# Optimization experiments

Measured on AMD Instinct MI355X. Metric: run time of the kernel, lower is better.

The kernel has to match this reference:

```python
"""One inference step (DEPTH layers) of a hybrid autoregressive decoder with parallel head groups.

Each layer: adaLN-modulated sandwich-normed token-mixing sub-layer, then an adaLN-modulated sandwich-normed SwiGLU FFN.
The token-mixing sub-layer has ONE combined input projection (D_MODEL -> 2048 columns) partitioned among four mixers,
each owning a 256-wide head group (4 heads / channel groups of 64):
  A conformer conv module: GLU -> causal depthwise conv (31) -> LayerNorm over channels -> swish
  B multi-scale causal pooling: trailing means over 2/4/8/16 positions minus token, per-group linear, per-channel scale
  C chunked spatial gating (gMLP): u * (tril(W_s) LN(v) + b) within 128-position chunks, one W_s per head
  D short gated conv (LFM2): B * conv3(C * h)
Head-group outputs are concatenated (1024) into ONE output projection.

Inputs:  x_prompt (BATCH, SEQ, D_MODEL), x_sample (DEC_BATCH, DEC_SEQ, D_MODEL),
         c_prompt (BATCH, D_MODEL), c_sample (DEC_BATCH, D_MODEL),
         state_conv_a (DEPTH, DEC_BATCH, 30, 256)  last 30 GLU-output rows of mixer A,
         state_pool_b (DEPTH, DEC_BATCH, 15, 256)  last 15 pooling-input rows of mixer B,
         state_conv_d (DEPTH, DEC_BATCH, 2, 256)   last 2 rows of C*h of mixer D, then weights.
Returns (y_prompt (BATCH, SEQ, D_MODEL), y_sample (DEC_BATCH, DEC_SEQ, D_MODEL),
         new_conv_a_prompt (DEPTH, BATCH, 30, 256), new_pool_b_prompt (DEPTH, BATCH, 15, 256),
         new_conv_d_prompt (DEPTH, BATCH, 2, 256),
         new_conv_a_sample (DEPTH, DEC_BATCH, 30, 256), new_pool_b_sample (DEPTH, DEC_BATCH, 15, 256),
         new_conv_d_sample (DEPTH, DEC_BATCH, 2, 256),
         new_gmlp_v_sample (DEPTH, DEC_BATCH, DEC_SEQ, 256)  normalised v rows of the newly opened chunk).
"""
import jax, jax.numpy as jnp
from jax import lax
import numpy as np

D_MODEL = 1024
BATCH = 8
SEQ = 2048
DEPTH = 2
DEC_BATCH = 128
DEC_SEQ = 1

D_MIX = D_MODEL
N_MIXERS = 4
GROUP_W = D_MIX // N_MIXERS
HEADS_PER_MIXER = 4
IN_WIDTH = 8 * GROUP_W
CONV_A_WIDTH = 31
CONV_D_WIDTH = 3
POOL_WINDOWS = (2, 4, 8, 16)
POOL_BUF = max(POOL_WINDOWS) - 1
CHUNK = 128
D_FF = -(-8 * D_MODEL // (3 * 256)) * 256
N_MOD = 6
RMS_EPS = 1e-6
LN_EPS = 1e-5


def rmsnorm(x, g):
    xf = x.astype(jnp.float32)
    y = xf * lax.rsqrt(jnp.mean(xf * xf, axis=-1, keepdims=True) + RMS_EPS)
    return (y * g.astype(jnp.float32)).astype(x.dtype)


def layernorm(x, g, b):
    xf = x.astype(jnp.float32)
    mu = jnp.mean(xf, axis=-1, keepdims=True)
    var = jnp.mean(jnp.square(xf - mu), axis=-1, keepdims=True)
    y = (xf - mu) * lax.rsqrt(var + LN_EPS)
    return (y * g.astype(jnp.float32) + b.astype(jnp.float32)).astype(x.dtype)


def causal_depthwise(z_ext, w):
    c = z_ext.shape[-1]
    return lax.conv_general_dilated(z_ext, w[:, None, :].astype(z_ext.dtype), (1,), 'VALID',
                                    dimension_numbers=('NWC', 'WIO', 'NWC'),
                                    feature_group_count=c)


def multiscale_pool(z_ext, n_prev, w_lin, scale):
    bsz, length, c = z_ext.shape
    t_new = length - n_prev
    gc = c // len(POOL_WINDOWS)
    zf = z_ext.astype(jnp.float32)
    csum = jnp.concatenate([jnp.zeros((bsz, 1, c), jnp.float32), jnp.cumsum(zf, axis=1)], axis=1)
    j = np.arange(n_prev, length)
    outs = []
    for g, w in enumerate(POOL_WINDOWS):
        s_g = csum[..., g * gc:(g + 1) * gc]
        start = np.maximum(j + 1 - w, 0)
        cnt = jnp.asarray((j + 1 - start).astype(np.float32))
        mean = (jnp.take(s_g, j + 1, axis=1) - jnp.take(s_g, start, axis=1)) / cnt[None, :, None]
        outs.append(mean - zf[:, n_prev:, g * gc:(g + 1) * gc])
    d = jnp.stack(outs, axis=2).astype(z_ext.dtype)
    y = jnp.einsum('btgc,gcd->btgd', d, w_lin).reshape(bsz, t_new, c)
    return y * scale


def spatial_gating(v, w_s, b_s):
    bsz, t, c = v.shape
    nc = -(-t // CHUNK)
    vp = jnp.pad(v, ((0, 0), (0, nc * CHUNK - t), (0, 0)))
    vp = vp.reshape(bsz, nc, CHUNK, HEADS_PER_MIXER, c // HEADS_PER_MIXER)
    mask = np.tril(np.ones((CHUNK, CHUNK), dtype=bool))
    wm = jnp.where(mask[None], w_s, jnp.zeros_like(w_s))
    out = jnp.einsum('hij,bnjhc->bnihc', wm, vp) + b_s.T[None, None, :, :, None]
    return out.reshape(bsz, nc * CHUNK, c)[:, :t]


def token_mixer(h, buf_a, buf_b, buf_d, p):
    proj = h @ p['w_in']
    a_val, a_gate, b_in, c_u, c_v, d_b, d_c, d_h = jnp.split(proj, 8, axis=-1)
    za = a_val * jax.nn.sigmoid(a_gate)
    za_ext = jnp.concatenate([buf_a, za], axis=1)
    ya = causal_depthwise(za_ext, p['conv_a_w']) + p['conv_a_b']
    ya = jax.nn.silu(layernorm(ya, p['ln_a_g'], p['ln_a_b']))
    zb_ext = jnp.concatenate([buf_b, b_in], axis=1)
    yb = multiscale_pool(zb_ext, buf_b.shape[1], p['pool_w'], p['pool_scale'])
    vn = layernorm(c_v, p['ln_c_g'], p['ln_c_b'])
    yc = c_u * spatial_gating(vn, p['sgu_w'], p['sgu_b'])
    zd_ext = jnp.concatenate([buf_d, d_c * d_h], axis=1)
    yd = d_b * causal_depthwise(zd_ext, p['conv_d_w'])
    out = jnp.concatenate([ya, yb, yc, yd], axis=-1) @ p['w_out']
    return (out, za_ext[:, -(CONV_A_WIDTH - 1):], zb_ext[:, -POOL_BUF:],
            zd_ext[:, -(CONV_D_WIDTH - 1):], vn)


def decoder_layer(x, c, buf_a, buf_b, buf_d, p):
    mod = (jax.nn.silu(c) @ p['w_ada'] + p['b_ada'])[:, None, :]
    sh1, sc1, gt1, sh2, sc2, gt2 = jnp.split(mod, N_MOD, axis=-1)
    h = rmsnorm(x, p['g_pre_mix']) * (1 + sc1) + sh1
    m, na, nb, nd, vn = token_mixer(h, buf_a, buf_b, buf_d, p)
    x = x + gt1 * rmsnorm(m, p['g_post_mix'])
    h = rmsnorm(x, p['g_pre_ffn']) * (1 + sc2) + sh2
    f = (jax.nn.silu(h @ p['w_gate']) * (h @ p['w_up'])) @ p['w_down']
    x = x + gt2 * rmsnorm(f, p['g_post_ffn'])
    return x, na, nb, nd, vn


def setup_inputs(seed: int = 0) -> dict:
    key = jax.random.key(seed)
    ks = jax.random.split(key, 32)
    nrm = jax.random.normal
    f32 = jnp.float32
    L, D, G = DEPTH, D_MODEL, GROUP_W
    def gain(k, shape):
        return 1.0 + 0.05 * nrm(k, shape, f32)
    return {
        'x_prompt': nrm(ks[0], (BATCH, SEQ, D), f32),
        'x_sample': nrm(ks[1], (DEC_BATCH, DEC_SEQ, D), f32),
        'c_prompt': nrm(ks[2], (BATCH, D), f32),
        'c_sample': nrm(ks[3], (DEC_BATCH, D), f32),
        'state_conv_a': 0.5 * nrm(ks[4], (L, DEC_BATCH, CONV_A_WIDTH - 1, G), f32),
        'state_pool_b': nrm(ks[5], (L, DEC_BATCH, POOL_BUF, G), f32),
        'state_conv_d': 0.5 * nrm(ks[6], (L, DEC_BATCH, CONV_D_WIDTH - 1, G), f32),
        'w_ada': nrm(ks[7], (L, D, N_MOD * D), f32) * D ** -0.5,
        'b_ada': 0.01 * nrm(ks[8], (L, N_MOD * D), f32),
        'g_pre_mix': gain(ks[9], (L, D)),
        'g_post_mix': gain(ks[10], (L, D)),
        'w_in': nrm(ks[11], (L, D, IN_WIDTH), f32) * D ** -0.5,
        'conv_a_w': nrm(ks[12], (L, CONV_A_WIDTH, G), f32) * CONV_A_WIDTH ** -0.5,
        'conv_a_b': 0.02 * nrm(ks[13], (L, G), f32),
        'ln_a_g': gain(ks[14], (L, G)),
        'ln_a_b': 0.02 * nrm(ks[15], (L, G), f32),
        'pool_w': nrm(ks[16], (L, len(POOL_WINDOWS), G // len(POOL_WINDOWS), G // len(POOL_WINDOWS)), f32) * (G // len(POOL_WINDOWS)) ** -0.5,
        'pool_scale': gain(ks[17], (L, G)),
        'ln_c_g': gain(ks[18], (L, G)),
        'ln_c_b': 0.02 * nrm(ks[19], (L, G), f32),
        'sgu_w': nrm(ks[20], (L, HEADS_PER_MIXER, CHUNK, CHUNK), f32) * CHUNK ** -0.5,
        'sgu_b': 1.0 + 0.1 * nrm(ks[21], (L, HEADS_PER_MIXER, CHUNK), f32),
        'conv_d_w': nrm(ks[22], (L, CONV_D_WIDTH, G), f32) * CONV_D_WIDTH ** -0.5,
        'w_out': nrm(ks[23], (L, D_MIX, D), f32) * D_MIX ** -0.5,
        'g_pre_ffn': gain(ks[24], (L, D)),
        'g_post_ffn': gain(ks[25], (L, D)),
        'w_gate': nrm(ks[26], (L, D, D_FF), f32) * D ** -0.5,
        'w_up': nrm(ks[27], (L, D, D_FF), f32) * D ** -0.5,
        'w_down': nrm(ks[28], (L, D_FF, D), f32) * D_FF ** -0.5,
    }


def reference(x_prompt, x_sample, c_prompt, c_sample, state_conv_a, state_pool_b, state_conv_d,
              w_ada, b_ada, g_pre_mix, g_post_mix, w_in, conv_a_w, conv_a_b, ln_a_g, ln_a_b,
              pool_w, pool_scale, ln_c_g, ln_c_b, sgu_w, sgu_b, conv_d_w, w_out,
              g_pre_ffn, g_post_ffn, w_gate, w_up, w_down):
    bp, dt = x_prompt.shape[0], x_prompt.dtype
    buf_a_p = jnp.zeros((bp, CONV_A_WIDTH - 1, GROUP_W), dt)
    buf_b_p = jnp.zeros((bp, 0, GROUP_W), dt)
    buf_d_p = jnp.zeros((bp, CONV_D_WIDTH - 1, GROUP_W), dt)
    xp, xs = x_prompt, x_sample
    na_p, nb_p, nd_p, na_s, nb_s, nd_s, nv_s = [], [], [], [], [], [], []
    for l in range(DEPTH):
        p = {'w_ada': w_ada[l], 'b_ada': b_ada[l], 'g_pre_mix': g_pre_mix[l], 'g_post_mix': g_post_mix[l],
             'w_in': w_in[l], 'conv_a_w': conv_a_w[l], 'conv_a_b': conv_a_b[l], 'ln_a_g': ln_a_g[l],
             'ln_a_b': ln_a_b[l], 'pool_w': pool_w[l], 'pool_scale': pool_scale[l], 'ln_c_g': ln_c_g[l],
             'ln_c_b': ln_c_b[l], 'sgu_w': sgu_w[l], 'sgu_b': sgu_b[l], 'conv_d_w': conv_d_w[l],
             'w_out': w_out[l], 'g_pre_ffn': g_pre_ffn[l], 'g_post_ffn': g_post_ffn[l],
             'w_gate': w_gate[l], 'w_up': w_up[l], 'w_down': w_down[l]}
        xp, a_p, b_p, d_p, _ = decoder_layer(xp, c_prompt, buf_a_p, buf_b_p, buf_d_p, p)
        xs, a_s, b_s, d_s, v_s = decoder_layer(xs, c_sample, state_conv_a[l], state_pool_b[l],
                                               state_conv_d[l], p)
        na_p.append(a_p); nb_p.append(b_p); nd_p.append(d_p)
        na_s.append(a_s); nb_s.append(b_s); nd_s.append(d_s); nv_s.append(v_s)
    return (xp, xs,
            jnp.stack(na_p), jnp.stack(nb_p), jnp.stack(nd_p),
            jnp.stack(na_s), jnp.stack(nb_s), jnp.stack(nd_s), jnp.stack(nv_s))
```

## Files before the change

### kernel.hip

```cpp
#include <hip/hip_runtime.h>
#include <hip/hip_cooperative_groups.h>
#include <cstdio>
#include <cstdint>
namespace cg = cooperative_groups;
namespace pg8 {
#define PG8_LAS __attribute__((address_space(3)))
typedef unsigned short bf16_t;
typedef short bf16x8 __attribute__((ext_vector_type(8)));
typedef float f32x4 __attribute__((ext_vector_type(4)));
typedef unsigned u32x4 __attribute__((ext_vector_type(4)));
constexpr int BM = 256, BK = 64, HALF = 128, HTB = HALF * BK * 2  , STAGE_BYTES = 8 * HTB, NXCD = 8, WGM = 8;

__host__ __device__ __forceinline__ int lds_byte(int r, int c) { const int st = (r >> 4) * 2 + (c >> 5), rr = r & 15, cc = c & 31, ob = rr * 64 + cc * 2; return st * 1024 + (ob ^ (((ob >> 9) & 1) << 5)); }
__host__ __device__ __forceinline__ void stage_rc(int b, int& R, int& C) { const int st = b / 1024, sb = b % 1024, swz = sb ^ (((sb >> 9) & 1) << 5); R = (st >> 1) * 16 + swz / 64; C = (st & 1) * 32 + (swz % 64) / 2; }
__host__ __device__ __forceinline__ int perm32(int rho) { const int n = rho >> 4, i = rho & 15; return 8 * (i >> 2) + 4 * n + (i & 3); }

struct Unit { int pm, pn; };
struct Gemm { const bf16_t* A; const bf16_t* Bt; int M, N, K; };

struct StaticOrder {
    int nM, nN, nwg, G, c;
    __host__ __device__ void init(int M, int N, int G_, int c_) { nM = M / BM; nN = N / BM; nwg = nM * nN; G = G_; c = c_; }
    __host__ __device__ bool next(int i, Unit& u) const {
        const long L = (long)i * G + c; if (L >= nwg) return false;
        int wgid = (int)L; { const int q = nwg / NXCD, r = nwg % NXCD, xcd = wgid % NXCD, off = wgid / NXCD; wgid = (xcd < r ? xcd * (q + 1) : r * (q + 1) + (xcd - r) * q) + off; }
        const int nig = WGM * nN, gid = wgid / nig, fm = gid * WGM, gsz = (nM - fm) < WGM ? (nM - fm) : WGM;
        u.pm = fm + ((wgid % nig) % gsz); u.pn = (wgid % nig) / gsz; return true;
    }
    __device__ __forceinline__ void a_ready(const Unit&) const {}
    __device__ __forceinline__ void done(const Unit&) const {}
};
__device__ __forceinline__ unsigned cvt_pk_bf16(float lo, float hi) { unsigned r; asm volatile("v_cvt_pk_bf16_f32 %0, %1, %2" : "=v"(r) : "v"(lo), "v"(hi)); return r; }
template <class Epi, class Sched, bool ALIGN_EPI = false, bool SP2 = false>
__device__ __forceinline__ void gemm_phase(PG8_LAS unsigned char* lds, const Gemm g, const Sched& S, const Epi& E) {
    int tid_ = threadIdx.x; asm volatile("" : "+v"(tid_)); const int tid = tid_, wid = __builtin_amdgcn_readfirstlane(tid >> 6), lane = tid & 63, wr = wid >> 2, wc = wid & 3, fr = lane & 15, fq = lane >> 4;
    const int K = g.K, nt = K / BK;
    unsigned voffA[2], voffB[2];
#pragma unroll
    for (int i = 0; i < 2; ++i) { int R, C; stage_rc(tid * 16 + i * 8192, R, C); const int Rb = Epi::PERM ? ((R & ~31) + perm32(R & 31)) : R;
        voffA[i] = (unsigned)(R * K + C) * 2u; voffB[i] = (unsigned)(Rb * K + C) * 2u; }
    const size_t kstep = (size_t)(BK * 2);
    const size_t hstep = (size_t)HALF * K * 2;
    const size_t tstep = 2 * hstep;
    const unsigned ldsw = (unsigned)wid * 1024u;
    const int aoff = lds_byte(wr * 64 + fr, fq * 8), boff = lds_byte(wc * 32 + fr, fq * 8);
#define PG8_SA(b, h) (((b) * 2 + (h)) * HTB)
#define PG8_SB(b, h) ((4 + (b) * 2 + (h)) * HTB)
#define PG8_STAGE(bufoff, gbase, voff) do { _Pragma("unroll") for (int _i = 0; _i < 2; ++_i) \
        __builtin_amdgcn_global_load_lds((const unsigned*)((const char*)(gbase) + (voff)[_i]), (PG8_LAS unsigned*)(lds + (bufoff) + ldsw + _i * 8192), 16, 0, 0); } while (0)
#define PG8_LDA(dst, b, h) do { _Pragma("unroll") for (int m = 0; m < 4; ++m) _Pragma("unroll") for (int k = 0; k < 2; ++k) dst[m][k] = *(const PG8_LAS bf16x8*)(lds + PG8_SA(b, h) + aoff + m * 2048 + k * 1024); } while (0)
#define PG8_LDB(dst, b, h) do { _Pragma("unroll") for (int n = 0; n < 2; ++n) _Pragma("unroll") for (int k = 0; k < 2; ++k) dst[n][k] = *(const PG8_LAS bf16x8*)(lds + PG8_SB(b, h) + boff + n * 2048 + k * 1024); } while (0)
#define PG8_MMA(ai, bj, At, Bt) do { __builtin_amdgcn_s_setprio(1); _Pragma("unroll") for (int m = 0; m < 4; ++m) _Pragma("unroll") for (int n = 0; n < 2; ++n) _Pragma("unroll") for (int k = 0; k < 2; ++k) \
        acc[ai][bj][m][n] = __builtin_amdgcn_mfma_f32_16x16x32_bf16(Bt[n][k], At[m][k], acc[ai][bj][m][n], 0, 0, 0); __builtin_amdgcn_s_setprio(0); } while (0)
#define PG8_WAIT_V(n) asm volatile("s_waitcnt vmcnt(" #n ")" ::: "memory")
#define PG8_WAIT_L(n) asm volatile("s_waitcnt lgkmcnt(" #n ")" ::: "memory")
#define PG8_BAR __builtin_amdgcn_s_barrier()
#define PG8_SCHED __builtin_amdgcn_sched_barrier(0)
    Unit cur, nxt; int ui = 0;
    if (!S.next(0, cur)) return;
    f32x4 acc[2][2][4][2];
#pragma unroll
    for (int a = 0; a < 2; ++a)
#pragma unroll
        for (int b = 0; b < 2; ++b)
#pragma unroll
            for (int m = 0; m < 4; ++m)
#pragma unroll
                for (int n = 0; n < 2; ++n) acc[a][b][m][n] = (f32x4){0.f, 0.f, 0.f, 0.f};
    bf16x8 At[4][2], B0[2][2], B1[2][2];
    const char* cA = (const char*)g.A + (size_t)cur.pm * tstep; const char* cB = (const char*)g.Bt + (size_t)cur.pn * tstep;
    S.a_ready(cur);
    if constexpr (SP2) {
        PG8_STAGE(PG8_SB(0, 0), cB, voffB); PG8_STAGE(PG8_SB(0, 1), cB + hstep, voffB); PG8_STAGE(PG8_SA(0, 0), cA, voffA); PG8_STAGE(PG8_SA(0, 1), cA + hstep, voffA);
        if (wr == 1) PG8_BAR;
        PG8_WAIT_V(2); PG8_BAR;
        PG8_STAGE(PG8_SB(1, 0), cB + kstep, voffB); PG8_STAGE(PG8_SA(1, 0), cA + kstep, voffA); PG8_STAGE(PG8_SB(1, 1), cB + hstep + kstep, voffB);
        PG8_WAIT_V(6); PG8_BAR;
    } else {
        PG8_STAGE(PG8_SB(0, 0), cB, voffB); PG8_STAGE(PG8_SA(0, 0), cA, voffA); PG8_STAGE(PG8_SB(0, 1), cB + hstep, voffB); PG8_STAGE(PG8_SA(0, 1), cA + hstep, voffA);
        if (wr == 1) PG8_BAR;
        PG8_WAIT_V(4); PG8_BAR;
        PG8_STAGE(PG8_SB(1, 0), cB + kstep, voffB); PG8_STAGE(PG8_SA(1, 0), cA + kstep, voffA); PG8_STAGE(PG8_SB(1, 1), cB + hstep + kstep, voffB);
        PG8_WAIT_V(6); PG8_BAR;
    }
    for (;;) {
        const bool has_next = S.next(ui + 1, nxt);
        const char* nA = has_next ? (const char*)g.A + (size_t)nxt.pm * tstep : cA; const char* nB = has_next ? (const char*)g.Bt + (size_t)nxt.pn * tstep : cB;
        for (int t = 0; t < nt; t += 2) {
            const bool last = (t == nt - 2);
            const char* a1 = cA + (size_t)(t + 1) * kstep;
            const char* a2 = last ? nA : cA + (size_t)(t + 2) * kstep; const char* b2 = last ? nB : cB + (size_t)(t + 2) * kstep;
            const char* a3 = a2 + kstep; const char* b3 = b2 + kstep;
            if (last && has_next) S.a_ready(nxt);
            if constexpr (SP2) {
            PG8_LDB(B0, 0, 0); PG8_LDB(B1, 0, 1); PG8_SCHED; PG8_LDA(At, 0, 0); PG8_STAGE(PG8_SA(1, 1), a1 + hstep, voffA);
            PG8_WAIT_V(8); PG8_WAIT_L(0); PG8_BAR; PG8_MMA(0, 0, At, B0); PG8_MMA(0, 1, At, B1); PG8_BAR; PG8_SCHED;
            PG8_LDA(At, 0, 1); PG8_STAGE(PG8_SB(0, 0), b2, voffB); PG8_STAGE(PG8_SB(0, 1), b2 + hstep, voffB); PG8_STAGE(PG8_SA(0, 0), a2, voffA);
            PG8_WAIT_V(8); PG8_WAIT_L(0); PG8_BAR; PG8_MMA(1, 0, At, B0); PG8_MMA(1, 1, At, B1); PG8_BAR; PG8_SCHED;
            PG8_LDB(B0, 1, 0); PG8_LDB(B1, 1, 1); PG8_SCHED; PG8_LDA(At, 1, 0); PG8_STAGE(PG8_SA(0, 1), a2 + hstep, voffA);
            PG8_WAIT_V(8); PG8_WAIT_L(0); PG8_BAR; PG8_MMA(0, 0, At, B0); PG8_MMA(0, 1, At, B1); PG8_BAR; PG8_SCHED;
            PG8_LDA(At, 1, 1); PG8_STAGE(PG8_SB(1, 0), b3, voffB); PG8_STAGE(PG8_SB(1, 1), b3 + hstep, voffB); PG8_STAGE(PG8_SA(1, 0), a3, voffA);
            PG8_WAIT_V(8); PG8_WAIT_L(0); PG8_BAR; PG8_MMA(1, 0, At, B0); PG8_MMA(1, 1, At, B1); PG8_BAR; PG8_SCHED;
            } else {
            PG8_LDB(B0, 0, 0); PG8_SCHED; PG8_LDA(At, 0, 0); PG8_STAGE(PG8_SA(1, 1), a1 + hstep, voffA);
            PG8_WAIT_L(8); PG8_BAR; PG8_WAIT_L(0); PG8_MMA(0, 0, At, B0); PG8_BAR; PG8_SCHED;
            PG8_LDB(B1, 0, 1); PG8_STAGE(PG8_SB(0, 0), b2, voffB);
            PG8_BAR; PG8_WAIT_L(0); PG8_MMA(0, 1, At, B1); PG8_BAR;
            PG8_LDA(At, 0, 1); PG8_STAGE(PG8_SA(0, 0), a2, voffA);
            PG8_BAR; PG8_WAIT_L(0); PG8_MMA(1, 0, At, B0); PG8_BAR; PG8_SCHED;
            PG8_STAGE(PG8_SB(0, 1), b2 + hstep, voffB);
            PG8_WAIT_V(6); PG8_BAR; PG8_MMA(1, 1, At, B1); PG8_BAR;
            PG8_LDB(B0, 1, 0); PG8_SCHED; PG8_LDA(At, 1, 0); PG8_STAGE(PG8_SA(0, 1), a2 + hstep, voffA);
            PG8_WAIT_L(8); PG8_BAR; PG8_WAIT_L(0); PG8_MMA(0, 0, At, B0); PG8_BAR; PG8_SCHED;
            PG8_LDB(B1, 1, 1); PG8_STAGE(PG8_SB(1, 0), b3, voffB);
            PG8_BAR; PG8_WAIT_L(0); PG8_MMA(0, 1, At, B1); PG8_BAR;
            PG8_LDA(At, 1, 1); PG8_STAGE(PG8_SA(1, 0), a3, voffA);
            PG8_BAR; PG8_WAIT_L(0); PG8_MMA(1, 0, At, B0); PG8_BAR; PG8_SCHED;
            PG8_STAGE(PG8_SB(1, 1), b3 + hstep, voffB);
            PG8_WAIT_V(6); PG8_BAR; PG8_MMA(1, 1, At, B1); PG8_BAR;
            }
        }
        if constexpr (ALIGN_EPI) { if (wr == 0) PG8_BAR; }
        if constexpr (!Epi::AFTER_DRAIN) { E(acc, cur, wr, wc, fr, fq); S.done(cur); }
        if (!has_next) break;
#pragma unroll
        for (int a = 0; a < 2; ++a)
#pragma unroll
            for (int b = 0; b < 2; ++b)
#pragma unroll
                for (int m = 0; m < 4; ++m)
#pragma unroll
                    for (int n = 0; n < 2; ++n) acc[a][b][m][n] = (f32x4){0.f, 0.f, 0.f, 0.f};
        cur = nxt; cA = nA; cB = nB; ++ui;
        if constexpr (ALIGN_EPI) { if (wr == 1) PG8_BAR; }
    }
    PG8_WAIT_V(0);
    if constexpr (!ALIGN_EPI) { if (wr == 0) PG8_BAR; }
    PG8_BAR;
    if constexpr (Epi::AFTER_DRAIN) { E.fused(acc, cur, wr, wc, fr, fq, lds, wid, lane); S.done(cur); }
#undef PG8_SA
#undef PG8_SB
#undef PG8_STAGE
#undef PG8_LDA
#undef PG8_LDB
#undef PG8_MMA
#undef PG8_WAIT_V
#undef PG8_WAIT_L
#undef PG8_BAR
#undef PG8_SCHED
}
}
#define LAS __attribute__((address_space(3)))
#define XB_TMO      128
#define XB_XCNT(j)  (256  + 64 * (j))
#define XB_XSUB(j)  (1280 + 64 * (j))
#define XB_XGEN(j)  (2304 + 64 * (j))
#define XB_TOP      3328
#define XB_TOPGEN   3392
#define XCD_BAR_WORDS 3456
#define XB_SPIN_CAP (1u << 18)

__device__ __forceinline__ unsigned xb_ld(unsigned* p)              { return __hip_atomic_load(p, __ATOMIC_RELAXED, __HIP_MEMORY_SCOPE_AGENT); }
__device__ __forceinline__ unsigned xb_add(unsigned* p, unsigned v) { return __hip_atomic_fetch_add(p, v, __ATOMIC_RELAXED, __HIP_MEMORY_SCOPE_AGENT); }
__device__ __forceinline__ unsigned xb_xcc_id() { return (unsigned)__builtin_amdgcn_s_getreg((3 << 11) | 20) & 0xFu; }
#define XB_SPIN(cond, bar) do { unsigned _sp = 0; while (cond) { __builtin_amdgcn_s_sleep(1); \
    if ((++_sp & 255u) == 0u) { if (xb_ld(&(bar)[XB_TMO])) break; if (_sp > XB_SPIN_CAP) { atomicAdd(&(bar)[XB_TMO], 1u); break; } } } } while (0)

struct XcdBarrier {
    unsigned* bar; unsigned x;
    volatile LAS unsigned* st;
};

__device__ __forceinline__ XcdBarrier xcd_barrier_post(unsigned* bar, volatile LAS unsigned* st) {
    XcdBarrier b; b.bar = bar; b.x = xb_xcc_id(); b.st = st;
    if (threadIdx.x == 0) (void)xb_add(&bar[XB_XCNT(b.x)], 1u);
    return b;
}
__device__ __forceinline__ void xcd_barrier_complete(unsigned* bar, unsigned x, unsigned& nloc, unsigned& nx) {
    const unsigned G = gridDim.x * gridDim.y * gridDim.z;
    unsigned sum, cnt, mine, sp = 0u;
    for (;;) {
        sum = 0u; cnt = 0u; mine = 0u;
#pragma unroll
        for (unsigned j = 0; j < 16; ++j) { const unsigned c = xb_ld(&bar[XB_XCNT(j)]); sum += c; cnt += (c > 0u) ? 1u : 0u; mine = (j == x) ? c : mine; }
        if (sum == G) break;
        __builtin_amdgcn_s_sleep(1);
        if ((++sp & 255u) == 0u) { if (xb_ld(&bar[XB_TMO])) break; if (sp > XB_SPIN_CAP) { atomicAdd(&bar[XB_TMO], 1u); break; } }
    }
    nloc = mine > 0u ? mine : 1u; nx = cnt > 0u ? cnt : 1u;
}

__device__ __forceinline__ void xcd_barrier(const XcdBarrier& b) {
    asm volatile("s_waitcnt vmcnt(0)" ::: "memory");
    __syncthreads();
    if (threadIdx.x == 0) {
        unsigned* bar = b.bar;
        __builtin_amdgcn_s_waitcnt(0);
        unsigned nloc = b.st[0], nx = b.st[1];
        if (nloc == 0u) { xcd_barrier_complete(bar, b.x, nloc, nx); b.st[0] = nloc; b.st[1] = nx; }
        const unsigned old = xb_add(&bar[XB_XSUB(b.x)], 1u);
        const unsigned gen = old / nloc;
        if (old + 1u == (gen + 1u) * nloc) {
            __builtin_amdgcn_fence(__ATOMIC_RELEASE, "agent");
            asm volatile("s_waitcnt vmcnt(0)" ::: "memory");
            const unsigned og = xb_add(&bar[XB_TOP], 1u);
            const unsigned tg = og / nx;
            if (og + 1u == (tg + 1u) * nx) xb_add(&bar[XB_TOPGEN], 1u);
            else XB_SPIN(xb_ld(&bar[XB_TOPGEN]) == tg, bar);
            __builtin_amdgcn_fence(__ATOMIC_ACQUIRE, "agent");
            xb_add(&bar[XB_XGEN(b.x)], 1u);
            asm volatile("s_waitcnt vmcnt(0)" ::: "memory");
        } else {
            XB_SPIN(xb_ld(&bar[XB_XGEN(b.x)]) == gen, bar);
            __builtin_amdgcn_fence(__ATOMIC_ACQUIRE, "agent");
            asm volatile("s_waitcnt vmcnt(0)" ::: "memory");
        }
    }
    __syncthreads();
}
#ifndef GEMM_MASK
#define GEMM_MASK 15
#endif
#ifndef REP_GEMM
#define REP_GEMM 1
#endif
#ifndef REP_MIX
#define REP_MIX 1
#endif
#ifndef REP_P0
#define REP_P0 1
#endif
#ifndef REP_NORM
#define REP_NORM 1
#endif
#ifndef REP_SYNC
#define REP_SYNC 1
#endif
#ifndef REP_SMALL
#define REP_SMALL 1
#endif

namespace mk {
using pg8::bf16_t; using pg8::bf16x8; using pg8::f32x4; using pg8::u32x4;
typedef unsigned u32x2 __attribute__((ext_vector_type(2)));

constexpr int D = 1024, NB = 8, SEQ = 2048, DEPTH = 2, NS = 128;
constexpr int MP = NB * SEQ;
constexpr int MT = MP + NS;
constexpr int INW = 2048, FF = 2816, NMOD = 6 * D, MODROWS = 144;
constexpr float RMS_EPS = 1e-6f, LN_EPS = 1e-5f;
constexpr int LDS_BYTES = 132096;

constexpr size_t O_Y = 0;
constexpr size_t O_NAP = (size_t)MT * D;
constexpr size_t O_NBP = O_NAP + (size_t)DEPTH * NB * 30 * 256;
constexpr size_t O_NDP = O_NBP + (size_t)DEPTH * NB * 15 * 256;
constexpr size_t O_NAS = O_NDP + (size_t)DEPTH * NB * 2 * 256;
constexpr size_t O_NBS = O_NAS + (size_t)DEPTH * NS * 30 * 256;
constexpr size_t O_NDS = O_NBS + (size_t)DEPTH * NS * 15 * 256;
constexpr size_t O_NVS = O_NDS + (size_t)DEPTH * NS * 2 * 256;
constexpr size_t O_END = O_NVS + (size_t)DEPTH * NS * 256;

constexpr size_t MiB = 1u << 20;
constexpr size_t WS_WIN = 1 * MiB, WS_WOUT = 9 * MiB, WS_WGU = 13 * MiB, WS_WDN = 35 * MiB, WS_MOD = 46 * MiB, WS_SC = 53 * MiB;
constexpr size_t WS_H = 54 * MiB, WS_PROJ = 87 * MiB, WS_MIX = 152 * MiB, WS_G = 87 * MiB, WS_MF = 185 * MiB, WS_WADA = 185 * MiB, WS_END = 250 * MiB;
static_assert(WS_WIN + 2ull * INW * D * 2 <= WS_WOUT && WS_WOUT + 2ull * D * D * 2 <= WS_WGU && WS_WGU + 2ull * 2 * FF * D * 2 <= WS_WDN && WS_WDN + 2ull * D * FF * 2 <= WS_MOD, "ws map 1");
static_assert(WS_MOD + 2ull * MODROWS * NMOD * 4 <= WS_SC && WS_SC + (size_t)MODROWS * D * 2 <= WS_H && WS_H + (size_t)MT * D * 2 <= WS_PROJ, "ws map 2");
static_assert(WS_PROJ + (size_t)MT * INW * 2 <= WS_MIX && WS_MIX + (size_t)MT * D * 2 <= WS_MF && WS_G + (size_t)MT * FF * 2 <= WS_MF && WS_MF + (size_t)MT * D * 4 <= WS_END && WS_WADA + 2ull * NMOD * D * 2 <= WS_END, "ws map 3");

struct Params {
    const float* in[29];
    float* out;
    unsigned char* ws;
    int ph_lo, ph_hi, coop, pad;
};
enum { I_XP = 0, I_XS, I_CP, I_CS, I_SA, I_SB, I_SD, I_WADA, I_BADA, I_GPREMIX, I_GPOSTMIX, I_WIN, I_CAW, I_CAB, I_LNAG, I_LNAB, I_POOLW, I_POOLS, I_LNCG, I_LNCB,
       I_SGUW, I_SGUB, I_CDW, I_WOUT, I_GPREFFN, I_GPOSTFFN, I_WGATE, I_WUP, I_WDOWN };

__device__ __forceinline__ int otid() { int t = threadIdx.x; asm volatile("" : "+v"(t)); return t; }
#define LDS_WAIT() asm volatile("s_waitcnt lgkmcnt(0)" ::: "memory")

__device__ __forceinline__ float bf2f(unsigned short h) { return __uint_as_float((unsigned)h << 16); }
__device__ __forceinline__ float bflo(unsigned w) { return __uint_as_float(w << 16); }
__device__ __forceinline__ float bfhi(unsigned w) { return __uint_as_float(w & 0xffff0000u); }
__device__ __forceinline__ unsigned pk2(float lo, float hi) { return pg8::cvt_pk_bf16(lo, hi); }
__device__ __forceinline__ unsigned short f2bf(float f) { return (unsigned short)(pk2(f, 0.f) & 0xffffu); }
__device__ __forceinline__ float sigmoid_(float x) { return __builtin_amdgcn_rcpf(1.f + __expf(-x)); }
__device__ __forceinline__ float silu_(float x) { return x * sigmoid_(x); }
__device__ __forceinline__ float wave_sum(float v) {
#pragma unroll
    for (int o = 1; o < 64; o <<= 1) v += __shfl_xor(v, o);
    return v;
}
__device__ __forceinline__ float sum4(f32x4 v) { return (v.x + v.y) + (v.z + v.w); }
__device__ __forceinline__ float dot4(f32x4 v) { return (v.x * v.x + v.y * v.y) + (v.z * v.z + v.w * v.w); }

struct EpiStoreBf16 {
    static constexpr bool PERM = true, AFTER_DRAIN = false;
    bf16_t* O; int ldc;
    __device__ __forceinline__ void operator()(const f32x4 (&acc)[2][2][4][2], const pg8::Unit& u, int wr, int wc, int fr, int fq) const {
        const int row0 = u.pm * 256 + wr * 64 + fr, col0 = u.pn * 256 + wc * 32 + 8 * fq;
#pragma unroll
        for (int ai = 0; ai < 2; ++ai)
#pragma unroll
            for (int m = 0; m < 4; ++m) { bf16_t* rowp = O + (size_t)(row0 + ai * 128 + m * 16) * ldc + col0;
#pragma unroll
                for (int bj = 0; bj < 2; ++bj) { const f32x4 v0 = acc[ai][bj][m][0], v1 = acc[ai][bj][m][1];
                    u32x4 w; w.x = pk2(v0[0], v0[1]); w.y = pk2(v0[2], v0[3]); w.z = pk2(v1[0], v1[1]); w.w = pk2(v1[2], v1[3]);
                    *(u32x4*)(rowp + bj * 128) = w; } }
    }
};
struct EpiStoreF32 {
    static constexpr bool PERM = false, AFTER_DRAIN = false;
    float* O; int ldc;
    __device__ __forceinline__ void operator()(const f32x4 (&acc)[2][2][4][2], const pg8::Unit& u, int wr, int wc, int fr, int fq) const {
        const int row0 = u.pm * 256 + wr * 64 + fr, col0 = u.pn * 256 + wc * 32 + 4 * fq;
#pragma unroll
        for (int ai = 0; ai < 2; ++ai)
#pragma unroll
            for (int m = 0; m < 4; ++m) { float* rowp = O + (size_t)(row0 + ai * 128 + m * 16) * ldc + col0;
#pragma unroll
                for (int bj = 0; bj < 2; ++bj)
#pragma unroll
                    for (int n = 0; n < 2; ++n) *(f32x4*)(rowp + bj * 128 + n * 16) = acc[ai][bj][m][n]; }
    }
};
struct EpiSwiGLU {
    static constexpr bool PERM = true, AFTER_DRAIN = false;
    bf16_t* O;
    __device__ __forceinline__ void operator()(const f32x4 (&acc)[2][2][4][2], const pg8::Unit& u, int wr, int wc, int fr, int fq) const {
        const int row0 = u.pm * 256 + wr * 64 + fr, col0 = u.pn * 128 + wc * 32 + 8 * fq;
#pragma unroll
        for (int ai = 0; ai < 2; ++ai)
#pragma unroll
            for (int m = 0; m < 4; ++m) { bf16_t* rowp = O + (size_t)(row0 + ai * 128 + m * 16) * FF + col0;
                const f32x4 g0 = acc[ai][0][m][0], g1 = acc[ai][0][m][1], u0 = acc[ai][1][m][0], u1 = acc[ai][1][m][1];
                u32x4 w; w.x = pk2(silu_(g0[0]) * u0[0], silu_(g0[1]) * u0[1]); w.y = pk2(silu_(g0[2]) * u0[2], silu_(g0[3]) * u0[3]);
                w.z = pk2(silu_(g1[0]) * u1[0], silu_(g1[1]) * u1[1]); w.w = pk2(silu_(g1[2]) * u1[2], silu_(g1[3]) * u1[3]);
                *(u32x4*)rowp = w; }
    }
};

template <int NMT, int MODE>
__device__ __forceinline__ void small_gemm_item(unsigned char* lds, const bf16_t* A, const bf16_t* B0, const bf16_t* B1, int K, void* out, int ldc, int col0, const float* bias) {
    const int tid = otid(), wid = tid >> 6, lane = tid & 63, fr = lane & 15, fq = lane >> 4;
    const int ksteps = K / 256;
    const int kbeg = wid * ksteps * 32 + 8 * fq;
    constexpr int NACC = NMT * (MODE == 2 ? 2 : 1);
    f32x4 acc[NACC];
#pragma unroll
    for (int i = 0; i < NACC; ++i) acc[i] = (f32x4){0.f, 0.f, 0.f, 0.f};
    const bf16_t* ap = A + (size_t)fr * K + kbeg;
    const bf16_t* bp0 = B0 + (size_t)fr * K + kbeg;
    const bf16_t* bp1 = (MODE == 2) ? B1 + (size_t)fr * K + kbeg : bp0;
    for (int ks = 0; ks < ksteps; ++ks) {
        const bf16x8 b0 = *(const bf16x8*)(bp0 + 32 * ks);
        bf16x8 b1 = b0; if (MODE == 2) b1 = *(const bf16x8*)(bp1 + 32 * ks);
#pragma unroll
        for (int mt = 0; mt < NMT; ++mt) {
            const bf16x8 a = *(const bf16x8*)(ap + (size_t)mt * 16 * K + 32 * ks);
            acc[mt] = __builtin_amdgcn_mfma_f32_16x16x32_bf16(b0, a, acc[mt], 0, 0, 0);
            if (MODE == 2) acc[NMT + mt] = __builtin_amdgcn_mfma_f32_16x16x32_bf16(b1, a, acc[NMT + mt], 0, 0, 0);
        }
    }
    f32x4* red = (f32x4*)lds;
#pragma unroll
    for (int i = 0; i < NACC; ++i) red[(wid * NACC + i) * 64 + lane] = acc[i];
    __syncthreads();
    for (int mt = wid; mt < NMT; mt += 8) {
        f32x4 s = (f32x4){0.f, 0.f, 0.f, 0.f}, s2 = (f32x4){0.f, 0.f, 0.f, 0.f};
#pragma unroll
        for (int w = 0; w < 8; ++w) { s += red[(w * NACC + mt) * 64 + lane]; if (MODE == 2) s2 += red[(w * NACC + NMT + mt) * 64 + lane]; }
        const int row = 16 * mt + fr, col = col0 + 4 * fq;
        if (MODE == 0) { u32x2 w; w.x = pk2(s[0], s[1]); w.y = pk2(s[2], s[3]); *(u32x2*)((bf16_t*)out + (size_t)row * ldc + col) = w; }
        else if (MODE == 1) { if (bias) s += *(const f32x4*)(bias + col); *(f32x4*)((float*)out + (size_t)row * ldc + col) = s; }
        else { u32x2 w; w.x = pk2(silu_(s[0]) * s2[0], silu_(s[1]) * s2[1]); w.y = pk2(silu_(s[2]) * s2[2], silu_(s[3]) * s2[3]); *(u32x2*)((bf16_t*)out + (size_t)row * ldc + col) = w; }
    }
    __syncthreads();
}

__device__ __forceinline__ void transpose_item(const float* W, int N, bf16_t* WT, int K, int k0, int n0, int drow0, float* scr, int lane) {
#pragma unroll 8
    for (int i = 0; i < 32; ++i) { const int kk = 2 * i + (lane >> 5); scr[kk * 33 + (lane & 31)] = W[(size_t)(k0 + kk) * N + n0 + (lane & 31)]; }
    LDS_WAIT();
    const int c = lane & 7;
#pragma unroll
    for (int j = 0; j < 4; ++j) { const int n = (lane >> 3) + 8 * j; const float* s = scr + (8 * c) * 33 + n;
        u32x4 o; o.x = pk2(s[0 * 33], s[1 * 33]); o.y = pk2(s[2 * 33], s[3 * 33]); o.z = pk2(s[4 * 33], s[5 * 33]); o.w = pk2(s[6 * 33], s[7 * 33]);
        *(u32x4*)(WT + (size_t)(drow0 + n) * K + k0 + 8 * c) = o; }
    LDS_WAIT();
}
constexpr int IT_WIN = 16 * 64, IT_WOUT = 16 * 32, IT_WG = 16 * 88, IT_WDN = 44 * 32, IT_WADA = 16 * 192;
constexpr int IT_LAYER = IT_WIN + IT_WOUT + 2 * IT_WG + IT_WDN + IT_WADA;
__device__ __forceinline__ void p0_prologue(const Params& P, unsigned char* lds) {
    const int tid = otid(), wid = tid >> 6, lane = tid & 63;
    float* scr = (float*)(lds + wid * 8448);
    const int gw = blockIdx.x * 8 + wid, NGW = gridDim.x * 8;
    unsigned char* ws = P.ws;
    for (int it = gw; it < DEPTH * IT_LAYER; it += NGW) {
        const int l = it / IT_LAYER; int r = it % IT_LAYER;
        if (r < IT_WIN) { const int kb = r / 64, nb = r % 64; transpose_item(P.in[I_WIN] + (size_t)l * D * INW, INW, (bf16_t*)(ws + WS_WIN) + (size_t)l * INW * D, D, 64 * kb, 32 * nb, 32 * nb, scr, lane); continue; }
        r -= IT_WIN;
        if (r < IT_WOUT) { const int kb = r / 32, nb = r % 32; transpose_item(P.in[I_WOUT] + (size_t)l * D * D, D, (bf16_t*)(ws + WS_WOUT) + (size_t)l * D * D, D, 64 * kb, 32 * nb, 32 * nb, scr, lane); continue; }
        r -= IT_WOUT;
        if (r < 2 * IT_WG) { const int up = r >= IT_WG; if (up) r -= IT_WG; const int kb = r / 88, nb = r % 88, n0 = 32 * nb;
            transpose_item((up ? P.in[I_WUP] : P.in[I_WGATE]) + (size_t)l * D * FF, FF, (bf16_t*)(ws + WS_WGU) + (size_t)l * 2 * FF * D, D, 64 * kb, n0, 256 * (n0 >> 7) + (n0 & 127) + (up ? 128 : 0), scr, lane); continue; }
        r -= 2 * IT_WG;
        if (r < IT_WDN) { const int kb = r / 32, nb = r % 32; transpose_item(P.in[I_WDOWN] + (size_t)l * FF * D, D, (bf16_t*)(ws + WS_WDN) + (size_t)l * D * FF, FF, 64 * kb, 32 * nb, 32 * nb, scr, lane); continue; }
        r -= IT_WDN;
        { const int kb = r / 192, nb = r % 192; transpose_item(P.in[I_WADA] + (size_t)l * D * NMOD, NMOD, (bf16_t*)(ws + WS_WADA) + (size_t)l * NMOD * D, D, 64 * kb, 32 * nb, 32 * nb, scr, lane); }
    }
    bf16_t* SC = (bf16_t*)(ws + WS_SC);
    for (int row = gw; row < MODROWS; row += NGW) {
        const float* c = row < NB ? P.in[I_CP] + (size_t)row * D : (row < NB + NS ? P.in[I_CS] + (size_t)(row - NB) * D : nullptr);
#pragma unroll
        for (int j = 0; j < 4; ++j) { f32x4 v = (f32x4){0.f, 0.f, 0.f, 0.f}; if (c) v = *(const f32x4*)(c + 256 * j + 4 * lane);
            u32x2 w; w.x = pk2(c ? silu_(v.x) : 0.f, c ? silu_(v.y) : 0.f); w.y = pk2(c ? silu_(v.z) : 0.f, c ? silu_(v.w) : 0.f);
            *(u32x2*)(SC + (size_t)row * D + 256 * j + 4 * lane) = w; }
    }
}

__device__ __forceinline__ void norm_phase(const Params& P, int kind, int l, bool dry = false) {
    const int tid = otid(), wid = tid >> 6, lane = tid & 63;
    const int gw = blockIdx.x * 8 + wid, NGW = gridDim.x * 8;
    const float* MOD = (const float*)(P.ws + WS_MOD);
    const float* MF = (const float*)(P.ws + WS_MF);
    bf16_t* H = (bf16_t*)(P.ws + WS_H);
    float* X = P.out + O_Y;
    for (int row = gw; row < MT; row += NGW) {
        const int mrow = row < MP ? row / SEQ : NB + (row - MP);
        const float* modp = MOD + ((size_t)l * MODROWS + mrow) * NMOD;
        const float* xin = (l == 0 && kind <= 1) ? (row < MP ? P.in[I_XP] + (size_t)row * D : P.in[I_XS] + (size_t)(row - MP) * D) : X + (size_t)row * D;
        f32x4 xv[4];
#pragma unroll
        for (int j = 0; j < 4; ++j) xv[j] = *(const f32x4*)(xin + 256 * j + 4 * lane);
        if (kind >= 1) {
            f32x4 mv[4]; float ss = 0.f;
#pragma unroll
            for (int j = 0; j < 4; ++j) { mv[j] = *(const f32x4*)(MF + (size_t)row * D + 256 * j + 4 * lane); ss += dot4(mv[j]); }
            const float rs = rsqrtf(wave_sum(ss) * (1.f / D) + RMS_EPS);
            const float* gp = (kind == 1 ? P.in[I_GPOSTMIX] : P.in[I_GPOSTFFN]) + (size_t)l * D;
            const float* gt = modp + (kind == 1 ? 2 * D : 5 * D);
#pragma unroll
            for (int j = 0; j < 4; ++j) { const f32x4 g = *(const f32x4*)(gp + 256 * j + 4 * lane), t = *(const f32x4*)(gt + 256 * j + 4 * lane);
                xv[j] = xv[j] + t * (mv[j] * rs * g);
                if (!dry) *(f32x4*)(X + (size_t)row * D + 256 * j + 4 * lane) = xv[j]; }
        }
        if (kind != 2 || l + 1 < DEPTH) {
            float ss = 0.f;
#pragma unroll
            for (int j = 0; j < 4; ++j) ss += dot4(xv[j]);
            const float rs = rsqrtf(wave_sum(ss) * (1.f / D) + RMS_EPS);
            const float* gp; const float* sc; const float* sh;
            if (kind == 0) { gp = P.in[I_GPREMIX] + (size_t)l * D; sh = modp; sc = modp + D; }
            else if (kind == 1) { gp = P.in[I_GPREFFN] + (size_t)l * D; sh = modp + 3 * D; sc = modp + 4 * D; }
            else { gp = P.in[I_GPREMIX] + (size_t)(l + 1) * D; sh = modp + (size_t)MODROWS * NMOD; sc = sh + D; }
#pragma unroll
            for (int j = 0; j < 4; ++j) { const f32x4 g = *(const f32x4*)(gp + 256 * j + 4 * lane), a = *(const f32x4*)(sc + 256 * j + 4 * lane), b = *(const f32x4*)(sh + 256 * j + 4 * lane);
                const f32x4 h = (xv[j] * rs * g) * (a + 1.f) + b;
                u32x2 w; w.x = pk2(h.x, h.y); w.y = pk2(h.z, h.w);
                if (!dry) *(u32x2*)(H + (size_t)row * D + 256 * j + 4 * lane) = w; else if (w.x == 0x12345678u && w.y == 0x9abcdef0u) *(u32x2*)(H + (size_t)row * D + 256 * j + 4 * lane) = w; }
        }
    }
}

__device__ __forceinline__ void mix_prompt_item(const Params& P, int l, int b, int rb, unsigned char* lds) {
    const int tid = otid(), wid = tid >> 6, lane = tid & 63, fr = lane & 15, fq = lane >> 4;
    const int t0 = 64 * rb; const size_t R0 = (size_t)b * SEQ + t0;
    const bf16_t* PR = (const bf16_t*)(P.ws + WS_PROJ);
    bf16_t* MX = (bf16_t*)(P.ws + WS_MIX);
    float* out = P.out;
    {
        float* ZA = (float*)lds;
        for (int i = wid; i < 94; i += 8) {
            const int t = t0 - 30 + i; f32x4 z = (f32x4){0.f, 0.f, 0.f, 0.f};
            if (t >= 0) { const bf16_t* p = PR + ((size_t)b * SEQ + t) * INW + 4 * lane; const u32x2 av = *(const u32x2*)p, ag = *(const u32x2*)(p + 256);
                z.x = bflo(av.x) * sigmoid_(bflo(ag.x)); z.y = bfhi(av.x) * sigmoid_(bfhi(ag.x)); z.z = bflo(av.y) * sigmoid_(bflo(ag.y)); z.w = bfhi(av.y) * sigmoid_(bfhi(ag.y)); }
            *(f32x4*)(ZA + i * 256 + 4 * lane) = z;
        }
        __syncthreads();
        if (rb == 31) { float* o = out + O_NAP + ((size_t)(l * NB + b) * 30) * 256; for (int idx = tid; idx < 30 * 256; idx += 512) o[idx] = ZA[64 * 256 + idx]; }
        const int c = tid & 255, half = tid >> 8;
        float w[31], acc[32];
        const float* cw = P.in[I_CAW] + (size_t)l * 31 * 256 + c;
#pragma unroll
        for (int k = 0; k < 31; ++k) w[k] = cw[k * 256];
        const float bias = P.in[I_CAB][l * 256 + c];
#pragma unroll
        for (int r = 0; r < 32; ++r) acc[r] = bias;
        const float* zp = ZA + (32 * half) * 256 + c;
#pragma unroll
        for (int i = 0; i < 62; ++i) { const float z = zp[i * 256];
#pragma unroll
            for (int r = 0; r < 32; ++r) { const int k = i - r; if (k >= 0 && k <= 30) acc[r] = fmaf(w[k], z, acc[r]); } }
        __syncthreads();
        float* Y = (float*)lds;
#pragma unroll
        for (int r = 0; r < 32; ++r) Y[(32 * half + r) * 256 + c] = acc[r];
        __syncthreads();
        const f32x4 g = *(const f32x4*)(P.in[I_LNAG] + l * 256 + 4 * lane), bb = *(const f32x4*)(P.in[I_LNAB] + l * 256 + 4 * lane);
        for (int r = wid; r < 64; r += 8) {
            const f32x4 v = *(const f32x4*)(Y + r * 256 + 4 * lane);
            const float mean = wave_sum(sum4(v)) * (1.f / 256.f); const f32x4 d = v - mean;
            const float rstd = rsqrtf(wave_sum(dot4(d)) * (1.f / 256.f) + LN_EPS);
            const f32x4 y = d * rstd * g + bb;
            u32x2 o; o.x = pk2(silu_(y.x), silu_(y.y)); o.y = pk2(silu_(y.z), silu_(y.w));
            *(u32x2*)(MX + (R0 + r) * D + 4 * lane) = o;
        }
        __syncthreads();
    }
    {
        float* ZB = (float*)lds;
        bf16_t* DB = (bf16_t*)(lds + 80896);
        for (int i = wid; i < 79; i += 8) {
            const int t = t0 - 15 + i; f32x4 z = (f32x4){0.f, 0.f, 0.f, 0.f};
            if (t >= 0) { const u32x2 v = *(const u32x2*)(PR + ((size_t)b * SEQ + t) * INW + 512 + 4 * lane); z.x = bflo(v.x); z.y = bfhi(v.x); z.z = bflo(v.y); z.w = bfhi(v.y); }
            *(f32x4*)(ZB + i * 256 + 4 * lane) = z;
        }
        __syncthreads();
        if (rb == 31) { float* o = out + O_NBP + ((size_t)(l * NB + b) * 15) * 256; for (int idx = tid; idx < 15 * 256; idx += 512) o[idx] = ZB[64 * 256 + idx]; }
        {
            const int c = tid & 255, half = tid >> 8, w = 2 << (c >> 6), r0 = 32 * half;
            float sum = 0.f;
            for (int k = 1; k < w; ++k) sum += ZB[(r0 + 15 - k) * 256 + c];
            for (int r = 0; r < 32; ++r) {
                const float z = ZB[(r0 + r + 15) * 256 + c];
                sum += z;
                const int t = t0 + r0 + r; const int cnt = (t + 1 < w) ? t + 1 : w;
                const float d = sum * __builtin_amdgcn_rcpf((float)cnt) - z;
                DB[(r0 + r) * 264 + c] = f2bf(d);
                sum -= ZB[(r0 + r + 16 - w) * 256 + c];
            }
        }
        __syncthreads();
        {
            const int g = wid & 3, th = wid >> 2;
            const float* pw = P.in[I_POOLW] + ((size_t)(l * 4 + g) * 64) * 64;
            bf16x8 wf[4][2];
#pragma unroll
            for (int nt = 0; nt < 4; ++nt)
#pragma unroll
                for (int ks = 0; ks < 2; ++ks) { const float* q = pw + (size_t)(32 * ks + 8 * fq) * 64 + 16 * nt + fr;
                    u32x4 t; t.x = pk2(q[0], q[64]); t.y = pk2(q[128], q[192]); t.z = pk2(q[256], q[320]); t.w = pk2(q[384], q[448]);
                    wf[nt][ks] = __builtin_bit_cast(bf16x8, t); }
            f32x4 acc[2][4];
#pragma unroll
            for (int tt = 0; tt < 2; ++tt)
#pragma unroll
                for (int nt = 0; nt < 4; ++nt) acc[tt][nt] = (f32x4){0.f, 0.f, 0.f, 0.f};
#pragma unroll
            for (int tt = 0; tt < 2; ++tt)
#pragma unroll
                for (int ks = 0; ks < 2; ++ks) { const bf16x8 df = *(const bf16x8*)(DB + (32 * th + 16 * tt + fr) * 264 + 64 * g + 32 * ks + 8 * fq);
#pragma unroll
                    for (int nt = 0; nt < 4; ++nt) acc[tt][nt] = __builtin_amdgcn_mfma_f32_16x16x32_bf16(wf[nt][ks], df, acc[tt][nt], 0, 0, 0); }
#pragma unroll
            for (int tt = 0; tt < 2; ++tt)
#pragma unroll
                for (int nt = 0; nt < 4; ++nt) { const f32x4 sc = *(const f32x4*)(P.in[I_POOLS] + l * 256 + 64 * g + 16 * nt + 4 * fq); const f32x4 o = acc[tt][nt] * sc;
                    u32x2 w; w.x = pk2(o.x, o.y); w.y = pk2(o.z, o.w);
                    *(u32x2*)(MX + (R0 + 32 * th + 16 * tt + fr) * D + 256 + 64 * g + 16 * nt + 4 * fq) = w; }
        }
        __syncthreads();
    }
    {
        const int c2 = tid & 127, q = tid >> 7;
        const float* cw = P.in[I_CDW] + (size_t)l * 3 * 256 + 2 * c2;
        const float w0a = cw[0], w0b = cw[1], w1a = cw[256], w1b = cw[257], w2a = cw[512], w2b = cw[513];
        float zm2a = 0.f, zm2b = 0.f, zm1a = 0.f, zm1b = 0.f;
        for (int rr = -2; rr < 16; ++rr) {
            const int t = t0 + 16 * q + rr; float z0 = 0.f, z1 = 0.f; unsigned dbv = 0u;
            if (t >= 0) { const bf16_t* p = PR + ((size_t)b * SEQ + t) * INW + 2 * c2; const unsigned dc = *(const unsigned*)(p + 1536), dh = *(const unsigned*)(p + 1792);
                z0 = bflo(dc) * bflo(dh); z1 = bfhi(dc) * bfhi(dh); if (rr >= 0) dbv = *(const unsigned*)(p + 1280); }
            if (rr >= 0) {
                const float y0 = bflo(dbv) * (w0a * zm2a + w1a * zm1a + w2a * z0), y1 = bfhi(dbv) * (w0b * zm2b + w1b * zm1b + w2b * z1);
                *(unsigned*)(MX + (R0 + 16 * q + rr) * D + 768 + 2 * c2) = pk2(y0, y1);
                if (t >= SEQ - 2) { float* o = out + O_NDP + ((size_t)(l * NB + b) * 2 + (t - (SEQ - 2))) * 256 + 2 * c2; o[0] = z0; o[1] = z1; }
            }
            zm2a = zm1a; zm2b = zm1b; zm1a = z0; zm1b = z1;
        }
    }
    {
        const int n = rb >> 1, hf = rb & 1, nrows = 64 * (hf + 1);
        const size_t C0 = (size_t)b * SEQ + 128 * n;
        bf16_t* VT = (bf16_t*)lds;
        const float* lg = P.in[I_LNCG] + l * 256; const float* lb = P.in[I_LNCB] + l * 256;
        const float g0 = lg[lane], g1 = lg[lane + 64], g2 = lg[lane + 128], g3 = lg[lane + 192], b0 = lb[lane], b1 = lb[lane + 64], b2 = lb[lane + 128], b3 = lb[lane + 192];
        for (int j = wid; j < nrows; j += 8) {
            const bf16_t* p = PR + (C0 + j) * INW + 1024 + lane;
            const float v0 = bf2f(p[0]), v1 = bf2f(p[64]), v2 = bf2f(p[128]), v3 = bf2f(p[192]);
            const float mean = wave_sum((v0 + v1) + (v2 + v3)) * (1.f / 256.f);
            const float d0 = v0 - mean, d1 = v1 - mean, d2 = v2 - mean, d3 = v3 - mean;
            const float rstd = rsqrtf(wave_sum((d0 * d0 + d1 * d1) + (d2 * d2 + d3 * d3)) * (1.f / 256.f) + LN_EPS);
            VT[(lane) * 136 + j] = f2bf(d0 * rstd * g0 + b0); VT[(lane + 64) * 136 + j] = f2bf(d1 * rstd * g1 + b1);
            VT[(lane + 128) * 136 + j] = f2bf(d2 * rstd * g2 + b2); VT[(lane + 192) * 136 + j] = f2bf(d3 * rstd * g3 + b3);
        }
        __syncthreads();
        const int h = wid & 3, I0 = 64 * hf + 32 * (wid >> 2);
        const float* W = P.in[I_SGUW] + ((size_t)(l * 4 + h) * 128) * 128;
        f32x4 acc[2][4];
#pragma unroll
        for (int it = 0; it < 2; ++it)
#pragma unroll
            for (int nt = 0; nt < 4; ++nt) acc[it][nt] = (f32x4){0.f, 0.f, 0.f, 0.f};
#pragma unroll
        for (int it = 0; it < 2; ++it) {
            const int i0 = I0 + 16 * it, i = i0 + fr, nks = (i0 >> 5) + 1;
            for (int ks = 0; ks < nks; ++ks) {
                const int j0 = 32 * ks + 8 * fq;
                f32x4 wa = *(const f32x4*)(W + (size_t)i * 128 + j0), wb = *(const f32x4*)(W + (size_t)i * 128 + j0 + 4);
                wa.x = (j0 + 0 <= i) ? wa.x : 0.f; wa.y = (j0 + 1 <= i) ? wa.y : 0.f; wa.z = (j0 + 2 <= i) ? wa.z : 0.f; wa.w = (j0 + 3 <= i) ? wa.w : 0.f;
                wb.x = (j0 + 4 <= i) ? wb.x : 0.f; wb.y = (j0 + 5 <= i) ? wb.y : 0.f; wb.z = (j0 + 6 <= i) ? wb.z : 0.f; wb.w = (j0 + 7 <= i) ? wb.w : 0.f;
                u32x4 t; t.x = pk2(wa.x, wa.y); t.y = pk2(wa.z, wa.w); t.z = pk2(wb.x, wb.y); t.w = pk2(wb.z, wb.w);
                const bf16x8 wfrag = __builtin_bit_cast(bf16x8, t);
#pragma unroll
                for (int nt = 0; nt < 4; ++nt) { const bf16x8 vf = *(const bf16x8*)(VT + (64 * h + 16 * nt + fr) * 136 + j0);
                    acc[it][nt] = __builtin_amdgcn_mfma_f32_16x16x32_bf16(vf, wfrag, acc[it][nt], 0, 0, 0); }
            }
        }
#pragma unroll
        for (int it = 0; it < 2; ++it) {
            const int i = I0 + 16 * it + fr; const float bs = P.in[I_SGUB][(l * 4 + h) * 128 + i]; const size_t row = C0 + i;
#pragma unroll
            for (int nt = 0; nt < 4; ++nt) { const int cc = 64 * h + 16 * nt + 4 * fq; const u32x2 cu = *(const u32x2*)(PR + row * INW + 768 + cc);
                const f32x4 a = acc[it][nt] + bs;
                u32x2 o; o.x = pk2(bflo(cu.x) * a.x, bfhi(cu.x) * a.y); o.y = pk2(bflo(cu.y) * a.z, bfhi(cu.y) * a.w);
                *(u32x2*)(MX + row * D + 512 + cc) = o; }
        }
        __syncthreads();
    }
}

__device__ __forceinline__ void mix_sample_item(const Params& P, int l, int pair, unsigned char* lds) {
    const int tid = otid(), wid = tid >> 6, lane = tid & 63, c = tid & 255, hs = tid >> 8, s = 2 * pair + hs;
    const bf16_t* PR = (const bf16_t*)(P.ws + WS_PROJ);
    bf16_t* MX = (bf16_t*)(P.ws + WS_MIX);
    float* out = P.out;
    const size_t row = (size_t)MP + s;
    const bf16_t* p = PR + row * INW + c;
    const float av = bf2f(p[0]), ag = bf2f(p[256]), bi = bf2f(p[512]), cu = bf2f(p[768]), cv = bf2f(p[1024]), db = bf2f(p[1280]), dc = bf2f(p[1536]), dh = bf2f(p[1792]);
    const float za = av * sigmoid_(ag);
    const float* sa = P.in[I_SA] + ((size_t)(l * NS + s) * 30) * 256 + c;
    float* na = out + O_NAS + ((size_t)(l * NS + s) * 30) * 256 + c;
    const float* caw = P.in[I_CAW] + (size_t)l * 31 * 256 + c;
    float ya = P.in[I_CAB][l * 256 + c];
    for (int k = 0; k < 30; ++k) { const float z = sa[k * 256]; ya = fmaf(caw[k * 256], z, ya); if (k >= 1) na[(k - 1) * 256] = z; }
    ya = fmaf(caw[30 * 256], za, ya); na[29 * 256] = za;
    const int g = c >> 6, w = 2 << g;
    const float* sb = P.in[I_SB] + ((size_t)(l * NS + s) * 15) * 256 + c;
    float* nb = out + O_NBS + ((size_t)(l * NS + s) * 15) * 256 + c;
    float sum = bi;
    for (int k = 0; k < 15; ++k) { const float z = sb[k * 256]; if (k >= 16 - w) sum += z; if (k >= 1) nb[(k - 1) * 256] = z; }
    nb[14 * 256] = bi;
    const float dpool = sum * (1.f / (float)w) - bi;
    const float zd = dc * dh;
    const float* sd = P.in[I_SD] + ((size_t)(l * NS + s) * 2) * 256 + c;
    float* nd = out + O_NDS + ((size_t)(l * NS + s) * 2) * 256 + c;
    const float s0 = sd[0], s1 = sd[256];
    const float* cdw = P.in[I_CDW] + (size_t)l * 3 * 256 + c;
    const float yd = db * (cdw[0] * s0 + cdw[256] * s1 + cdw[512] * zd);
    nd[0] = s1; nd[256] = zd;
    const float r0 = wave_sum(ya), r1 = wave_sum(cv);
    float* RED = (float*)lds;
    float* DL = RED + 64;
    if (lane == 0) { RED[wid * 4 + 0] = r0; RED[wid * 4 + 1] = r1; }
    DL[hs * 256 + c] = dpool;
    __syncthreads();
    const int wb = hs * 16;
    const float meanA = ((RED[wb + 0] + RED[wb + 4]) + (RED[wb + 8] + RED[wb + 12])) * (1.f / 256.f);
    const float meanC = ((RED[wb + 1] + RED[wb + 5]) + (RED[wb + 9] + RED[wb + 13])) * (1.f / 256.f);
    const float da = ya - meanA, dcv = cv - meanC;
    const float q0 = wave_sum(da * da), q1 = wave_sum(dcv * dcv);
    if (lane == 0) { RED[wid * 4 + 2] = q0; RED[wid * 4 + 3] = q1; }
    __syncthreads();
    const float rstdA = rsqrtf(((RED[wb + 2] + RED[wb + 6]) + (RED[wb + 10] + RED[wb + 14])) * (1.f / 256.f) + LN_EPS);
    const float rstdC = rsqrtf(((RED[wb + 3] + RED[wb + 7]) + (RED[wb + 11] + RED[wb + 15])) * (1.f / 256.f) + LN_EPS);
    const float yA = silu_(da * rstdA * P.in[I_LNAG][l * 256 + c] + P.in[I_LNAB][l * 256 + c]);
    const float vn = dcv * rstdC * P.in[I_LNCG][l * 256 + c] + P.in[I_LNCB][l * 256 + c];
    out[O_NVS + (size_t)(l * NS + s) * 256 + c] = vn;
    const float yc = cu * (P.in[I_SGUW][((size_t)(l * 4 + g) * 128) * 128] * vn + P.in[I_SGUB][(l * 4 + g) * 128]);
    const float* pw = P.in[I_POOLW] + ((size_t)(l * 4 + g) * 64) * 64 + (c & 63);
    float yb = 0.f;
    for (int cc = 0; cc < 64; ++cc) yb = fmaf(DL[hs * 256 + 64 * g + cc], pw[cc * 64], yb);
    yb *= P.in[I_POOLS][l * 256 + c];
    MX[row * D + c] = f2bf(yA); MX[row * D + 256 + c] = f2bf(yb); MX[row * D + 512 + c] = f2bf(yc); MX[row * D + 768 + c] = f2bf(yd);
    __syncthreads();
}

__global__ void __launch_bounds__(512, 2) mk_fwd(Params P) {
    extern __shared__ __attribute__((aligned(16))) unsigned char lds[];
    const int G = gridDim.x, bx = blockIdx.x;
    unsigned char* ws = P.ws;
    bf16_t* const H = (bf16_t*)(ws + WS_H); bf16_t* const PROJ = (bf16_t*)(ws + WS_PROJ); bf16_t* const MIX = (bf16_t*)(ws + WS_MIX); bf16_t* const GB = (bf16_t*)(ws + WS_G);
    float* const MF = (float*)(ws + WS_MF);
    PG8_LAS unsigned char* ring = (PG8_LAS unsigned char*)lds;
    int ph = 0;
    if (P.pad == 0x7fffffff) cg::this_grid().sync();
    { volatile LAS unsigned* st = (volatile LAS unsigned*)(ring + 131072); if (threadIdx.x < 2) st[threadIdx.x] = 0u; __syncthreads(); }
    XcdBarrier xbar; xbar.bar = (unsigned*)ws; xbar.x = 0; xbar.st = nullptr;
    if (P.coop) xbar = xcd_barrier_post((unsigned*)ws, (volatile LAS unsigned*)(ring + 131072));
#define IN_PH() (P.ph_lo <= ph && ph < P.ph_hi)
#define SEAM() do { if (P.coop && P.ph_lo <= ph && ph + 1 < P.ph_hi) for (int rep_ = 0; rep_ < REP_SYNC; ++rep_) xcd_barrier(xbar); ++ph; } while (0)
    #ifndef NO_P0
    if (IN_PH()) for (int rep = 0; rep < REP_P0; ++rep) p0_prologue(P, lds);
#endif
    SEAM();
    if (IN_PH()) {

#ifndef NO_MOD
        for (int it = bx; it < DEPTH * (NMOD / 16); it += G) { const int l = it / (NMOD / 16), nt = it % (NMOD / 16);
            small_gemm_item<9, 1>(lds, (const bf16_t*)(ws + WS_SC), (const bf16_t*)(ws + WS_WADA) + ((size_t)l * NMOD + 16 * nt) * D, nullptr, D,
                                  (float*)(ws + WS_MOD) + (size_t)l * MODROWS * NMOD, NMOD, 16 * nt, P.in[I_BADA] + (size_t)l * NMOD); }
#endif

    }
    SEAM();
    for (int l = 0; l < DEPTH; ++l) {
        const bf16_t* WIN = (const bf16_t*)(ws + WS_WIN) + (size_t)l * INW * D; const bf16_t* WOUT = (const bf16_t*)(ws + WS_WOUT) + (size_t)l * D * D;
        const bf16_t* WGU = (const bf16_t*)(ws + WS_WGU) + (size_t)l * 2 * FF * D; const bf16_t* WDN = (const bf16_t*)(ws + WS_WDN) + (size_t)l * D * FF;
        if (l == 0) {
#ifndef NO_NORM
 if (IN_PH()) { for (int rep = 1; rep < REP_NORM; ++rep) norm_phase(P, 0, 0, true); norm_phase(P, 0, 0); }
#endif
 SEAM(); }
        if (IN_PH()) {
            pg8::Gemm g{H, WIN, MP, INW, D}; pg8::StaticOrder S; S.init(MP, INW, G, bx); EpiStoreBf16 E{PROJ, INW};
#if !defined(NO_GEMM) && (GEMM_MASK & 1)
            for (int rep = 0; rep < REP_GEMM; ++rep) pg8::gemm_phase<EpiStoreBf16, pg8::StaticOrder, true, true>(ring, g, S, E);
#endif
#ifndef NO_SMALL
            for (int rep = 0; rep < REP_SMALL; ++rep) for (int it = bx; it < INW / 16; it += G) small_gemm_item<8, 0>(lds, H + (size_t)MP * D, WIN + (size_t)16 * it * D, nullptr, D, PROJ + (size_t)MP * INW, INW, 16 * it, nullptr);
#endif
        }
        SEAM();
        if (IN_PH()) {
            for (int rep = 0; rep < REP_MIX; ++rep) for (int it = bx; it < NB * 32 + NS / 2; it += G) {
#ifndef NO_MIXP
 if (it < NB * 32) mix_prompt_item(P, l, it >> 5, it & 31, lds);
#endif
#ifndef NO_MIXS
 if (it >= NB * 32) mix_sample_item(P, l, it - NB * 32, lds);
#endif
 }
        }
        SEAM();
        if (IN_PH()) {
            pg8::Gemm g{MIX, WOUT, MP, D, D}; pg8::StaticOrder S; S.init(MP, D, G, bx); EpiStoreF32 E{MF, D};
#if !defined(NO_GEMM) && (GEMM_MASK & 2)
            for (int rep = 0; rep < REP_GEMM; ++rep) pg8::gemm_phase<EpiStoreF32, pg8::StaticOrder, true, true>(ring, g, S, E);
#endif
#ifndef NO_SMALL
            for (int rep = 0; rep < REP_SMALL; ++rep) for (int it = bx; it < D / 16; it += G) small_gemm_item<8, 1>(lds, MIX + (size_t)MP * D, WOUT + (size_t)16 * it * D, nullptr, D, MF + (size_t)MP * D, D, 16 * it, nullptr);
#endif
        }
        SEAM();
#ifndef NO_NORM
        if (IN_PH()) { for (int rep = 1; rep < REP_NORM; ++rep) norm_phase(P, 1, l, true); norm_phase(P, 1, l); }
#endif
        SEAM();
        if (IN_PH()) {
            pg8::Gemm g{H, WGU, MP, 2 * FF, D}; pg8::StaticOrder S; S.init(MP, 2 * FF, G, bx); EpiSwiGLU E{GB};
#if !defined(NO_GEMM) && (GEMM_MASK & 4)
            for (int rep = 0; rep < REP_GEMM; ++rep) pg8::gemm_phase<EpiSwiGLU, pg8::StaticOrder, true, true>(ring, g, S, E);
#endif
#ifndef NO_SMALL
            for (int rep = 0; rep < REP_SMALL; ++rep) for (int it = (bx + G / 2) % G; it < FF / 16; it += G) { const int ff0 = 16 * it; const bf16_t* b0 = WGU + (size_t)(256 * (ff0 >> 7) + (ff0 & 127)) * D;
                small_gemm_item<8, 2>(lds, H + (size_t)MP * D, b0, b0 + (size_t)128 * D, D, GB + (size_t)MP * FF, FF, ff0, nullptr); }
#endif
        }
        SEAM();
        if (IN_PH()) {
            pg8::Gemm g{GB, WDN, MP, D, FF}; pg8::StaticOrder S; S.init(MP, D, G, bx); EpiStoreF32 E{MF, D};
#if !defined(NO_GEMM) && (GEMM_MASK & 8)
            for (int rep = 0; rep < REP_GEMM; ++rep) pg8::gemm_phase<EpiStoreF32, pg8::StaticOrder, true, true>(ring, g, S, E);
#endif
#ifndef NO_SMALL
            for (int rep = 0; rep < REP_SMALL; ++rep) for (int it = bx; it < D / 16; it += G) small_gemm_item<8, 1>(lds, GB + (size_t)MP * FF, WDN + (size_t)16 * it * FF, nullptr, FF, MF + (size_t)MP * D, D, 16 * it, nullptr);
#endif
        }
        SEAM();
#ifndef NO_NORM
        if (IN_PH()) { for (int rep = 1; rep < REP_NORM; ++rep) norm_phase(P, 2, l, true); norm_phase(P, 2, l); }
#endif
        SEAM();
    }
#undef IN_PH
#undef SEAM
}
constexpr int N_PHASES = 2 + 1 + 7 * DEPTH;
}

#ifndef GEMM_MASK
#define GEMM_MASK 15
#endif
#ifndef MK_MULTI
#define MK_MULTI 0
#endif
extern "C" void kernel_launch(void* const* d_in, const int* in_sizes, int n_in, void* d_out, int out_size, void* d_ws, size_t ws_size, hipStream_t stream) {
    using namespace mk;
    static int grid = 0;
    if (grid == 0) {
        if (n_in != 29 || (size_t)out_size != O_END || ws_size < WS_END) { fprintf(stderr, "kernel_launch: unexpected shapes: n_in %d out %d ws %zu\n", n_in, out_size, ws_size); grid = -1; return; }
        int dev = 0, cus = 0, per_cu = 0;
        hipGetDevice(&dev); hipDeviceGetAttribute(&cus, hipDeviceAttributeMultiprocessorCount, dev);
        if (hipFuncSetAttribute((const void*)mk_fwd, hipFuncAttributeMaxDynamicSharedMemorySize, LDS_BYTES) != hipSuccess) { fprintf(stderr, "kernel_launch: hipFuncSetAttribute failed\n"); grid = -1; return; }
        if (hipOccupancyMaxActiveBlocksPerMultiprocessor(&per_cu, (const void*)mk_fwd, 512, LDS_BYTES) != hipSuccess || per_cu < 1) { fprintf(stderr, "kernel_launch: occupancy query says %d\n", per_cu); per_cu = 1; }
        (void)hipGetLastError();
        grid = cus * per_cu;
        fprintf(stderr, "kernel_launch: grid %d (cus %d x %d)\n", grid, cus, per_cu);
    }
    if (grid < 0) return;
    if (hipMemsetAsync(d_ws, 0, 65536, stream) != hipSuccess) { fprintf(stderr, "kernel_launch: memset failed\n"); return; }
    Params p{};
    for (int i = 0; i < 29; ++i) p.in[i] = (const float*)d_in[i];
    p.out = (float*)d_out; p.ws = (unsigned char*)d_ws;
#if MK_MULTI
    for (int ph = 0; ph < N_PHASES; ++ph) { p.ph_lo = ph; p.ph_hi = ph + 1; p.coop = 0; hipLaunchKernelGGL(mk_fwd, dim3(grid), dim3(512), LDS_BYTES, stream, p); }
#else
    p.ph_lo = 0; p.ph_hi = N_PHASES; p.coop = 1;
    void* args[] = {&p};
    hipError_t e = hipLaunchCooperativeKernel((void*)mk_fwd, dim3(grid), dim3(512), args, LDS_BYTES, stream);
    if (e != hipSuccess) fprintf(stderr, "kernel_launch: cooperative launch failed: %s (grid %d)\n", hipGetErrorString(e), grid);
#endif
}
```

Measured before the change: 1.422 ms.

## Batch loads into registers, DPP wave reductions, and compile-time phase gating in mixer kernels

The mixer stages are restructured so that global loads are issued in batches into register arrays before use. This covers the conv-A GLU rows, the pool-B rows, the conv-D rows, the gMLP LN rows, the sample states and the SGU u values. The causal conv loop is split into 8-row groups separated by sched barriers, and the pooling path is templated per window width. Wave reductions now use DPP plus readlane instead of shuffles, blockIdx is forced into a scalar register, and the per-phase runtime checks for range and barriers become compile-time constants when MK_MULTI is off. The aim is to raise memory-level parallelism and cut instruction and branch overhead, at the cost of higher register pressure under the 512x2 launch bounds.

```diff
diff --git a/kernel.hip b/kernel.hip
--- a/kernel.hip
+++ b/kernel.hip
@@ -218,6 +218,9 @@
     }
     __syncthreads();
 }
+#ifndef MK_MULTI
+#define MK_MULTI 0
+#endif
 #ifndef GEMM_MASK
 #define GEMM_MASK 15
 #endif
@@ -278,6 +281,7 @@
        I_SGUW, I_SGUB, I_CDW, I_WOUT, I_GPREFFN, I_GPOSTFFN, I_WGATE, I_WUP, I_WDOWN };
 
 __device__ __forceinline__ int otid() { int t = threadIdx.x; asm volatile("" : "+v"(t)); return t; }
+__device__ __forceinline__ int obx() { int t = blockIdx.x; asm volatile("" : "+s"(t)); return t; }
 #define LDS_WAIT() asm volatile("s_waitcnt lgkmcnt(0)" ::: "memory")
 
 __device__ __forceinline__ float bf2f(unsigned short h) { return __uint_as_float((unsigned)h << 16); }
@@ -287,10 +291,12 @@
 __device__ __forceinline__ unsigned short f2bf(float f) { return (unsigned short)(pk2(f, 0.f) & 0xffffu); }
 __device__ __forceinline__ float sigmoid_(float x) { return __builtin_amdgcn_rcpf(1.f + __expf(-x)); }
 __device__ __forceinline__ float silu_(float x) { return x * sigmoid_(x); }
+template <int CTRL> __device__ __forceinline__ float dpp_(float v) { return __builtin_bit_cast(float, __builtin_amdgcn_update_dpp(0, __builtin_bit_cast(int, v), CTRL, 0xf, 0xf, true)); }
 __device__ __forceinline__ float wave_sum(float v) {
-#pragma unroll
-    for (int o = 1; o < 64; o <<= 1) v += __shfl_xor(v, o);
-    return v;
+    v += dpp_<0xB1>(v); v += dpp_<0x4E>(v); v += dpp_<0x141>(v); v += dpp_<0x140>(v);
+    const int iv = __builtin_bit_cast(int, v);
+    return (__builtin_bit_cast(float, __builtin_amdgcn_readlane(iv, 0)) + __builtin_bit_cast(float, __builtin_amdgcn_readlane(iv, 16))) +
+           (__builtin_bit_cast(float, __builtin_amdgcn_readlane(iv, 32)) + __builtin_bit_cast(float, __builtin_amdgcn_readlane(iv, 48)));
 }
 __device__ __forceinline__ float sum4(f32x4 v) { return (v.x + v.y) + (v.z + v.w); }
 __device__ __forceinline__ float dot4(f32x4 v) { return (v.x * v.x + v.y * v.y) + (v.z * v.z + v.w * v.w); }
@@ -395,7 +401,7 @@
 __device__ __forceinline__ void p0_prologue(const Params& P, unsigned char* lds) {
     const int tid = otid(), wid = tid >> 6, lane = tid & 63;
     float* scr = (float*)(lds + wid * 8448);
-    const int gw = blockIdx.x * 8 + wid, NGW = gridDim.x * 8;
+    const int gw = obx() * 8 + wid, NGW = gridDim.x * 8;
     unsigned char* ws = P.ws;
     for (int it = gw; it < DEPTH * IT_LAYER; it += NGW) {
         const int l = it / IT_LAYER; int r = it % IT_LAYER;
@@ -422,7 +428,7 @@
 
 __device__ __forceinline__ void norm_phase(const Params& P, int kind, int l, bool dry = false) {
     const int tid = otid(), wid = tid >> 6, lane = tid & 63;
-    const int gw = blockIdx.x * 8 + wid, NGW = gridDim.x * 8;
+    const int gw = obx() * 8 + wid, NGW = gridDim.x * 8;
     const float* MOD = (const float*)(P.ws + WS_MOD);
     const float* MF = (const float*)(P.ws + WS_MF);
     bf16_t* H = (bf16_t*)(P.ws + WS_H);
@@ -464,19 +470,61 @@
     }
 }
 
+template <int W>
+__device__ __forceinline__ void pool_d(const float* ZB, bf16_t* DB, int c, int r0, int t0) {
+    float z[31 + W];
+#pragma unroll
+    for (int m = 0; m < 31 + W; ++m) z[m] = ZB[(r0 + 16 - W + m) * 256 + c];
+    float sum = 0.f;
+#pragma unroll
+    for (int k = 0; k < W - 1; ++k) sum += z[k];
+#pragma unroll
+    for (int r = 0; r < 32; ++r) {
+        const float zt = z[r + W - 1];
+        sum += zt;
+        const int t = t0 + r0 + r; const int cnt = (t + 1 < W) ? t + 1 : W;
+        DB[(r0 + r) * 264 + c] = f2bf(sum * __builtin_amdgcn_rcpf((float)cnt) - zt);
+        sum -= z[r];
+    }
+}
+template <int NR>
+__device__ __forceinline__ void c_stage(const bf16_t* __restrict__ PR, size_t C0, bf16_t* VT, int wid, int lane, const float* lg, const float* lb) {
+    const float g0 = lg[lane], g1 = lg[lane + 64], g2 = lg[lane + 128], g3 = lg[lane + 192], b0 = lb[lane], b1 = lb[lane + 64], b2 = lb[lane + 128], b3 = lb[lane + 192];
+#pragma unroll 1
+    for (int j8 = 0; j8 < NR; j8 += 8) {
+        unsigned short v[8][4];
+#pragma unroll
+        for (int jj = 0; jj < 8; ++jj) { const bf16_t* p = PR + (C0 + wid + 8 * (j8 + jj)) * INW + 1024 + lane; v[jj][0] = p[0]; v[jj][1] = p[64]; v[jj][2] = p[128]; v[jj][3] = p[192]; }
+#pragma unroll
+        for (int jj = 0; jj < 8; ++jj) {
+            const int j = wid + 8 * (j8 + jj);
+            const float v0 = bf2f(v[jj][0]), v1 = bf2f(v[jj][1]), v2 = bf2f(v[jj][2]), v3 = bf2f(v[jj][3]);
+            const float mean = wave_sum((v0 + v1) + (v2 + v3)) * (1.f / 256.f);
+            const float d0 = v0 - mean, d1 = v1 - mean, d2 = v2 - mean, d3 = v3 - mean;
+            const float rstd = rsqrtf(wave_sum((d0 * d0 + d1 * d1) + (d2 * d2 + d3 * d3)) * (1.f / 256.f) + LN_EPS);
+            VT[(lane) * 136 + j] = f2bf(d0 * rstd * g0 + b0); VT[(lane + 64) * 136 + j] = f2bf(d1 * rstd * g1 + b1);
+            VT[(lane + 128) * 136 + j] = f2bf(d2 * rstd * g2 + b2); VT[(lane + 192) * 136 + j] = f2bf(d3 * rstd * g3 + b3);
+        }
+    }
+}
 __device__ __forceinline__ void mix_prompt_item(const Params& P, int l, int b, int rb, unsigned char* lds) {
     const int tid = otid(), wid = tid >> 6, lane = tid & 63, fr = lane & 15, fq = lane >> 4;
     const int t0 = 64 * rb; const size_t R0 = (size_t)b * SEQ + t0;
-    const bf16_t* PR = (const bf16_t*)(P.ws + WS_PROJ);
-    bf16_t* MX = (bf16_t*)(P.ws + WS_MIX);
-    float* out = P.out;
+    const bf16_t* __restrict__ PR = (const bf16_t*)(P.ws + WS_PROJ);
+    bf16_t* __restrict__ MX = (bf16_t*)(P.ws + WS_MIX);
+    float* __restrict__ out = P.out;
+#ifndef NO_SEC_A
     {
         float* ZA = (float*)lds;
-        for (int i = wid; i < 94; i += 8) {
-            const int t = t0 - 30 + i; f32x4 z = (f32x4){0.f, 0.f, 0.f, 0.f};
-            if (t >= 0) { const bf16_t* p = PR + ((size_t)b * SEQ + t) * INW + 4 * lane; const u32x2 av = *(const u32x2*)p, ag = *(const u32x2*)(p + 256);
-                z.x = bflo(av.x) * sigmoid_(bflo(ag.x)); z.y = bfhi(av.x) * sigmoid_(bfhi(ag.x)); z.z = bflo(av.y) * sigmoid_(bflo(ag.y)); z.w = bfhi(av.y) * sigmoid_(bfhi(ag.y)); }
-            *(f32x4*)(ZA + i * 256 + 4 * lane) = z;
+        {
+            u32x2 av[12], ag[12];
+#pragma unroll
+            for (int jj = 0; jj < 12; ++jj) { const int i = wid + 8 * jj, t = t0 - 30 + i; av[jj] = (u32x2){0u, 0u}; ag[jj] = (u32x2){0u, 0u};
+                if (i < 94 && t >= 0) { const bf16_t* p = PR + ((size_t)b * SEQ + t) * INW + 4 * lane; av[jj] = *(const u32x2*)p; ag[jj] = *(const u32x2*)(p + 256); } }
+#pragma unroll
+            for (int jj = 0; jj < 12; ++jj) { const int i = wid + 8 * jj;
+                if (i < 94) { f32x4 z; z.x = bflo(av[jj].x) * sigmoid_(bflo(ag[jj].x)); z.y = bfhi(av[jj].x) * sigmoid_(bfhi(ag[jj].x)); z.z = bflo(av[jj].y) * sigmoid_(bflo(ag[jj].y)); z.w = bfhi(av[jj].y) * sigmoid_(bfhi(ag[jj].y));
+                    *(f32x4*)(ZA + i * 256 + 4 * lane) = z; } }
         }
         __syncthreads();
         if (rb == 31) { float* o = out + O_NAP + ((size_t)(l * NB + b) * 30) * 256; for (int idx = tid; idx < 30 * 256; idx += 512) o[idx] = ZA[64 * 256 + idx]; }
@@ -490,47 +538,51 @@
         for (int r = 0; r < 32; ++r) acc[r] = bias;
         const float* zp = ZA + (32 * half) * 256 + c;
 #pragma unroll
-        for (int i = 0; i < 62; ++i) { const float z = zp[i * 256];
-#pragma unroll
-            for (int r = 0; r < 32; ++r) { const int k = i - r; if (k >= 0 && k <= 30) acc[r] = fmaf(w[k], z, acc[r]); } }
+        for (int r8 = 0; r8 < 4; ++r8) {
+#pragma unroll
+            for (int i = 0; i < 38; ++i) { const float z = zp[(8 * r8 + i) * 256];
+#pragma unroll
+                for (int r = 0; r < 8; ++r) { const int k = i - r; if (k >= 0 && k <= 30) acc[8 * r8 + r] = fmaf(w[k], z, acc[8 * r8 + r]); } }
+            __builtin_amdgcn_sched_barrier(0);
+        }
         __syncthreads();
         float* Y = (float*)lds;
 #pragma unroll
         for (int r = 0; r < 32; ++r) Y[(32 * half + r) * 256 + c] = acc[r];
         __syncthreads();
         const f32x4 g = *(const f32x4*)(P.in[I_LNAG] + l * 256 + 4 * lane), bb = *(const f32x4*)(P.in[I_LNAB] + l * 256 + 4 * lane);
-        for (int r = wid; r < 64; r += 8) {
-            const f32x4 v = *(const f32x4*)(Y + r * 256 + 4 * lane);
-            const float mean = wave_sum(sum4(v)) * (1.f / 256.f); const f32x4 d = v - mean;
+        f32x4 v[8];
+#pragma unroll
+        for (int jj = 0; jj < 8; ++jj) v[jj] = *(const f32x4*)(Y + (wid + 8 * jj) * 256 + 4 * lane);
+#pragma unroll
+        for (int jj = 0; jj < 8; ++jj) {
+            const float mean = wave_sum(sum4(v[jj])) * (1.f / 256.f); const f32x4 d = v[jj] - mean;
             const float rstd = rsqrtf(wave_sum(dot4(d)) * (1.f / 256.f) + LN_EPS);
             const f32x4 y = d * rstd * g + bb;
             u32x2 o; o.x = pk2(silu_(y.x), silu_(y.y)); o.y = pk2(silu_(y.z), silu_(y.w));
-            *(u32x2*)(MX + (R0 + r) * D + 4 * lane) = o;
+            *(u32x2*)(MX + (R0 + wid + 8 * jj) * D + 4 * lane) = o;
         }
         __syncthreads();
     }
+#endif
+#ifndef NO_SEC_B
     {
         float* ZB = (float*)lds;
         bf16_t* DB = (bf16_t*)(lds + 80896);
-        for (int i = wid; i < 79; i += 8) {
-            const int t = t0 - 15 + i; f32x4 z = (f32x4){0.f, 0.f, 0.f, 0.f};
-            if (t >= 0) { const u32x2 v = *(const u32x2*)(PR + ((size_t)b * SEQ + t) * INW + 512 + 4 * lane); z.x = bflo(v.x); z.y = bfhi(v.x); z.z = bflo(v.y); z.w = bfhi(v.y); }
-            *(f32x4*)(ZB + i * 256 + 4 * lane) = z;
+        {
+            u32x2 zv[10];
+#pragma unroll
+            for (int jj = 0; jj < 10; ++jj) { const int i = wid + 8 * jj, t = t0 - 15 + i; zv[jj] = (u32x2){0u, 0u};
+                if (i < 79 && t >= 0) zv[jj] = *(const u32x2*)(PR + ((size_t)b * SEQ + t) * INW + 512 + 4 * lane); }
+#pragma unroll
+            for (int jj = 0; jj < 10; ++jj) { const int i = wid + 8 * jj;
+                if (i < 79) { f32x4 z; z.x = bflo(zv[jj].x); z.y = bfhi(zv[jj].x); z.z = bflo(zv[jj].y); z.w = bfhi(zv[jj].y); *(f32x4*)(ZB + i * 256 + 4 * lane) = z; } }
         }
         __syncthreads();
         if (rb == 31) { float* o = out + O_NBP + ((size_t)(l * NB + b) * 15) * 256; for (int idx = tid; idx < 15 * 256; idx += 512) o[idx] = ZB[64 * 256 + idx]; }
         {
-            const int c = tid & 255, half = tid >> 8, w = 2 << (c >> 6), r0 = 32 * half;
-            float sum = 0.f;
-            for (int k = 1; k < w; ++k) sum += ZB[(r0 + 15 - k) * 256 + c];
-            for (int r = 0; r < 32; ++r) {
-                const float z = ZB[(r0 + r + 15) * 256 + c];
-                sum += z;
-                const int t = t0 + r0 + r; const int cnt = (t + 1 < w) ? t + 1 : w;
-                const float d = sum * __builtin_amdgcn_rcpf((float)cnt) - z;
-                DB[(r0 + r) * 264 + c] = f2bf(d);
-                sum -= ZB[(r0 + r + 16 - w) * 256 + c];
-            }
+            const int c = tid & 255, r0 = 32 * (tid >> 8), gsel = wid & 3;
+            if (gsel == 0) pool_d<2>(ZB, DB, c, r0, t0); else if (gsel == 1) pool_d<4>(ZB, DB, c, r0, t0); else if (gsel == 2) pool_d<8>(ZB, DB, c, r0, t0); else pool_d<16>(ZB, DB, c, r0, t0);
         }
         __syncthreads();
         {
@@ -563,38 +615,34 @@
         }
         __syncthreads();
     }
+#endif
+#ifndef NO_SEC_D
     {
         const int c2 = tid & 127, q = tid >> 7;
         const float* cw = P.in[I_CDW] + (size_t)l * 3 * 256 + 2 * c2;
         const float w0a = cw[0], w0b = cw[1], w1a = cw[256], w1b = cw[257], w2a = cw[512], w2b = cw[513];
-        float zm2a = 0.f, zm2b = 0.f, zm1a = 0.f, zm1b = 0.f;
-        for (int rr = -2; rr < 16; ++rr) {
-            const int t = t0 + 16 * q + rr; float z0 = 0.f, z1 = 0.f; unsigned dbv = 0u;
-            if (t >= 0) { const bf16_t* p = PR + ((size_t)b * SEQ + t) * INW + 2 * c2; const unsigned dc = *(const unsigned*)(p + 1536), dh = *(const unsigned*)(p + 1792);
-                z0 = bflo(dc) * bflo(dh); z1 = bfhi(dc) * bfhi(dh); if (rr >= 0) dbv = *(const unsigned*)(p + 1280); }
-            if (rr >= 0) {
-                const float y0 = bflo(dbv) * (w0a * zm2a + w1a * zm1a + w2a * z0), y1 = bfhi(dbv) * (w0b * zm2b + w1b * zm1b + w2b * z1);
-                *(unsigned*)(MX + (R0 + 16 * q + rr) * D + 768 + 2 * c2) = pk2(y0, y1);
-                if (t >= SEQ - 2) { float* o = out + O_NDP + ((size_t)(l * NB + b) * 2 + (t - (SEQ - 2))) * 256 + 2 * c2; o[0] = z0; o[1] = z1; }
-            }
-            zm2a = zm1a; zm2b = zm1b; zm1a = z0; zm1b = z1;
-        }
-    }
+        unsigned dcv[18], dhv[18], dbv[16];
+#pragma unroll
+        for (int k = 0; k < 18; ++k) { const int t = t0 + 16 * q + k - 2; dcv[k] = 0u; dhv[k] = 0u; if (k >= 2) dbv[k - 2] = 0u;
+            if (t >= 0) { const bf16_t* p = PR + ((size_t)b * SEQ + t) * INW + 2 * c2; dcv[k] = *(const unsigned*)(p + 1536); dhv[k] = *(const unsigned*)(p + 1792); if (k >= 2) dbv[k - 2] = *(const unsigned*)(p + 1280); } }
+        float za[18], zb[18];
+#pragma unroll
+        for (int k = 0; k < 18; ++k) { za[k] = bflo(dcv[k]) * bflo(dhv[k]); zb[k] = bfhi(dcv[k]) * bfhi(dhv[k]); }
+#pragma unroll
+        for (int r = 0; r < 16; ++r) {
+            const float y0 = bflo(dbv[r]) * (w0a * za[r] + w1a * za[r + 1] + w2a * za[r + 2]), y1 = bfhi(dbv[r]) * (w0b * zb[r] + w1b * zb[r + 1] + w2b * zb[r + 2]);
+            *(unsigned*)(MX + (R0 + 16 * q + r) * D + 768 + 2 * c2) = pk2(y0, y1);
+        }
+        if (rb == 31 && q == 3) { float* o = out + O_NDP + ((size_t)(l * NB + b) * 2) * 256 + 2 * c2; o[0] = za[16]; o[1] = zb[16]; o[256] = za[17]; o[257] = zb[17]; }
+    }
+#endif
+#ifndef NO_SEC_C
     {
-        const int n = rb >> 1, hf = rb & 1, nrows = 64 * (hf + 1);
+        const int n = rb >> 1, hf = rb & 1;
         const size_t C0 = (size_t)b * SEQ + 128 * n;
         bf16_t* VT = (bf16_t*)lds;
-        const float* lg = P.in[I_LNCG] + l * 256; const float* lb = P.in[I_LNCB] + l * 256;
-        const float g0 = lg[lane], g1 = lg[lane + 64], g2 = lg[lane + 128], g3 = lg[lane + 192], b0 = lb[lane], b1 = lb[lane + 64], b2 = lb[lane + 128], b3 = lb[lane + 192];
-        for (int j = wid; j < nrows; j += 8) {
-            const bf16_t* p = PR + (C0 + j) * INW + 1024 + lane;
-            const float v0 = bf2f(p[0]), v1 = bf2f(p[64]), v2 = bf2f(p[128]), v3 = bf2f(p[192]);
-            const float mean = wave_sum((v0 + v1) + (v2 + v3)) * (1.f / 256.f);
-            const float d0 = v0 - mean, d1 = v1 - mean, d2 = v2 - mean, d3 = v3 - mean;
-            const float rstd = rsqrtf(wave_sum((d0 * d0 + d1 * d1) + (d2 * d2 + d3 * d3)) * (1.f / 256.f) + LN_EPS);
-            VT[(lane) * 136 + j] = f2bf(d0 * rstd * g0 + b0); VT[(lane + 64) * 136 + j] = f2bf(d1 * rstd * g1 + b1);
-            VT[(lane + 128) * 136 + j] = f2bf(d2 * rstd * g2 + b2); VT[(lane + 192) * 136 + j] = f2bf(d3 * rstd * g3 + b3);
-        }
+        if (hf) c_stage<16>(PR, C0, VT, wid, lane, P.in[I_LNCG] + l * 256, P.in[I_LNCB] + l * 256);
+        else c_stage<8>(PR, C0, VT, wid, lane, P.in[I_LNCG] + l * 256, P.in[I_LNCB] + l * 256);
         __syncthreads();
         const int h = wid & 3, I0 = 64 * hf + 32 * (wid >> 2);
         const float* W = P.in[I_SGUW] + ((size_t)(l * 4 + h) * 128) * 128;
@@ -603,6 +651,11 @@
         for (int it = 0; it < 2; ++it)
 #pragma unroll
             for (int nt = 0; nt < 4; ++nt) acc[it][nt] = (f32x4){0.f, 0.f, 0.f, 0.f};
+        u32x2 cuv[2][4];
+#pragma unroll
+        for (int it = 0; it < 2; ++it)
+#pragma unroll
+            for (int nt = 0; nt < 4; ++nt) cuv[it][nt] = *(const u32x2*)(PR + (C0 + I0 + 16 * it + fr) * INW + 768 + 64 * h + 16 * nt + 4 * fq);
 #pragma unroll
         for (int it = 0; it < 2; ++it) {
             const int i0 = I0 + 16 * it, i = i0 + fr, nks = (i0 >> 5) + 1;
@@ -622,41 +675,51 @@
         for (int it = 0; it < 2; ++it) {
             const int i = I0 + 16 * it + fr; const float bs = P.in[I_SGUB][(l * 4 + h) * 128 + i]; const size_t row = C0 + i;
 #pragma unroll
-            for (int nt = 0; nt < 4; ++nt) { const int cc = 64 * h + 16 * nt + 4 * fq; const u32x2 cu = *(const u32x2*)(PR + row * INW + 768 + cc);
+            for (int nt = 0; nt < 4; ++nt) { const int cc = 64 * h + 16 * nt + 4 * fq; const u32x2 cu = cuv[it][nt];
                 const f32x4 a = acc[it][nt] + bs;
                 u32x2 o; o.x = pk2(bflo(cu.x) * a.x, bfhi(cu.x) * a.y); o.y = pk2(bflo(cu.y) * a.z, bfhi(cu.y) * a.w);
                 *(u32x2*)(MX + row * D + 512 + cc) = o; }
         }
         __syncthreads();
     }
+#endif
 }
 
 __device__ __forceinline__ void mix_sample_item(const Params& P, int l, int pair, unsigned char* lds) {
     const int tid = otid(), wid = tid >> 6, lane = tid & 63, c = tid & 255, hs = tid >> 8, s = 2 * pair + hs;
-    const bf16_t* PR = (const bf16_t*)(P.ws + WS_PROJ);
-    bf16_t* MX = (bf16_t*)(P.ws + WS_MIX);
-    float* out = P.out;
+    const bf16_t* __restrict__ PR = (const bf16_t*)(P.ws + WS_PROJ);
+    bf16_t* __restrict__ MX = (bf16_t*)(P.ws + WS_MIX);
+    float* __restrict__ out = P.out;
     const size_t row = (size_t)MP + s;
     const bf16_t* p = PR + row * INW + c;
     const float av = bf2f(p[0]), ag = bf2f(p[256]), bi = bf2f(p[512]), cu = bf2f(p[768]), cv = bf2f(p[1024]), db = bf2f(p[1280]), dc = bf2f(p[1536]), dh = bf2f(p[1792]);
+    const float* __restrict__ sa = P.in[I_SA] + ((size_t)(l * NS + s) * 30) * 256 + c;
+    const float* __restrict__ sb = P.in[I_SB] + ((size_t)(l * NS + s) * 15) * 256 + c;
+    const float* __restrict__ sd = P.in[I_SD] + ((size_t)(l * NS + s) * 2) * 256 + c;
+    const float* __restrict__ caw = P.in[I_CAW] + (size_t)l * 31 * 256 + c;
+    float sav[30], sbv[15], cwv[31];
+#pragma unroll
+    for (int k = 0; k < 30; ++k) sav[k] = sa[k * 256];
+#pragma unroll
+    for (int k = 0; k < 15; ++k) sbv[k] = sb[k * 256];
+#pragma unroll
+    for (int k = 0; k < 31; ++k) cwv[k] = caw[k * 256];
+    const float s0 = sd[0], s1 = sd[256];
     const float za = av * sigmoid_(ag);
-    const float* sa = P.in[I_SA] + ((size_t)(l * NS + s) * 30) * 256 + c;
     float* na = out + O_NAS + ((size_t)(l * NS + s) * 30) * 256 + c;
-    const float* caw = P.in[I_CAW] + (size_t)l * 31 * 256 + c;
     float ya = P.in[I_CAB][l * 256 + c];
-    for (int k = 0; k < 30; ++k) { const float z = sa[k * 256]; ya = fmaf(caw[k * 256], z, ya); if (k >= 1) na[(k - 1) * 256] = z; }
-    ya = fmaf(caw[30 * 256], za, ya); na[29 * 256] = za;
+#pragma unroll
+    for (int k = 0; k < 30; ++k) { ya = fmaf(cwv[k], sav[k], ya); if (k >= 1) na[(k - 1) * 256] = sav[k]; }
+    ya = fmaf(cwv[30], za, ya); na[29 * 256] = za;
     const int g = c >> 6, w = 2 << g;
-    const float* sb = P.in[I_SB] + ((size_t)(l * NS + s) * 15) * 256 + c;
     float* nb = out + O_NBS + ((size_t)(l * NS + s) * 15) * 256 + c;
     float sum = bi;
-    for (int k = 0; k < 15; ++k) { const float z = sb[k * 256]; if (k >= 16 - w) sum += z; if (k >= 1) nb[(k - 1) * 256] = z; }
+#pragma unroll
+    for (int k = 0; k < 15; ++k) { if (k >= 16 - w) sum += sbv[k]; if (k >= 1) nb[(k - 1) * 256] = sbv[k]; }
     nb[14 * 256] = bi;
     const float dpool = sum * (1.f / (float)w) - bi;
     const float zd = dc * dh;
-    const float* sd = P.in[I_SD] + ((size_t)(l * NS + s) * 2) * 256 + c;
     float* nd = out + O_NDS + ((size_t)(l * NS + s) * 2) * 256 + c;
-    const float s0 = sd[0], s1 = sd[256];
     const float* cdw = P.in[I_CDW] + (size_t)l * 3 * 256 + c;
     const float yd = db * (cdw[0] * s0 + cdw[256] * s1 + cdw[512] * zd);
     nd[0] = s1; nd[256] = zd;
@@ -679,8 +742,9 @@
     const float vn = dcv * rstdC * P.in[I_LNCG][l * 256 + c] + P.in[I_LNCB][l * 256 + c];
     out[O_NVS + (size_t)(l * NS + s) * 256 + c] = vn;
     const float yc = cu * (P.in[I_SGUW][((size_t)(l * 4 + g) * 128) * 128] * vn + P.in[I_SGUB][(l * 4 + g) * 128]);
-    const float* pw = P.in[I_POOLW] + ((size_t)(l * 4 + g) * 64) * 64 + (c & 63);
+    const float* __restrict__ pw = P.in[I_POOLW] + ((size_t)(l * 4 + g) * 64) * 64 + (c & 63);
     float yb = 0.f;
+#pragma unroll 16
     for (int cc = 0; cc < 64; ++cc) yb = fmaf(DL[hs * 256 + 64 * g + cc], pw[cc * 64], yb);
     yb *= P.in[I_POOLS][l * 256 + c];
     MX[row * D + c] = f2bf(yA); MX[row * D + 256 + c] = f2bf(yb); MX[row * D + 512 + c] = f2bf(yc); MX[row * D + 768 + c] = f2bf(yd);
@@ -689,7 +753,8 @@
 
 __global__ void __launch_bounds__(512, 2) mk_fwd(Params P) {
     extern __shared__ __attribute__((aligned(16))) unsigned char lds[];
-    const int G = gridDim.x, bx = blockIdx.x;
+    const int G = gridDim.x;
+#define bx obx()
     unsigned char* ws = P.ws;
     bf16_t* const H = (bf16_t*)(ws + WS_H); bf16_t* const PROJ = (bf16_t*)(ws + WS_PROJ); bf16_t* const MIX = (bf16_t*)(ws + WS_MIX); bf16_t* const GB = (bf16_t*)(ws + WS_G);
     float* const MF = (float*)(ws + WS_MF);
@@ -698,9 +763,17 @@
     if (P.pad == 0x7fffffff) cg::this_grid().sync();
     { volatile LAS unsigned* st = (volatile LAS unsigned*)(ring + 131072); if (threadIdx.x < 2) st[threadIdx.x] = 0u; __syncthreads(); }
     XcdBarrier xbar; xbar.bar = (unsigned*)ws; xbar.x = 0; xbar.st = nullptr;
-    if (P.coop) xbar = xcd_barrier_post((unsigned*)ws, (volatile LAS unsigned*)(ring + 131072));
+    if (!MK_MULTI) xbar = xcd_barrier_post((unsigned*)ws, (volatile LAS unsigned*)(ring + 131072));
+#if MK_MULTI
 #define IN_PH() (P.ph_lo <= ph && ph < P.ph_hi)
-#define SEAM() do { if (P.coop && P.ph_lo <= ph && ph + 1 < P.ph_hi) for (int rep_ = 0; rep_ < REP_SYNC; ++rep_) xcd_barrier(xbar); ++ph; } while (0)
+#else
+#define IN_PH() (true)
+#endif
+#if MK_MULTI
+#define SEAM() do { ++ph; } while (0)
+#else
+#define SEAM() do { for (int rep_ = 0; rep_ < REP_SYNC; ++rep_) xcd_barrier(xbar); ++ph; } while (0)
+#endif
     #ifndef NO_P0
     if (IN_PH()) for (int rep = 0; rep < REP_P0; ++rep) p0_prologue(P, lds);
 #endif
@@ -784,6 +857,7 @@
 #endif
         SEAM();
     }
+#undef bx
 #undef IN_PH
 #undef SEAM
 }
@@ -792,9 +866,6 @@
 
 #ifndef GEMM_MASK
 #define GEMM_MASK 15
-#endif
-#ifndef MK_MULTI
-#define MK_MULTI 0
 #endif
 extern "C" void kernel_launch(void* const* d_in, const int* in_sizes, int n_in, void* d_out, int out_size, void* d_ws, size_t ws_size, hipStream_t stream) {
     using namespace mk;
```

New measurement: 1.328 ms. 6.6% less time.
